# Optimization experiments

Measured on AMD Instinct MI355X. Metric: run time of the kernel, lower is better.

The kernel has to match this reference:

```python
"""One inference step (two trunk layers) of a hybrid recurrent decoder whose every layer is a single
mixer sub-layer made of four parallel head groups: S5 | HGRN2 | GLA | RetNet, each widened with a SiLU gate path.
The prompt group and the sample group share the same weights.

Inputs:
  x_prompt (BATCH, SEQ, D_MODEL), x_sample (DEC_BATCH, DEC_SEQ, D_MODEL)
  state_s5_re, state_s5_im : (DEPTH, DEC_BATCH, S5_GROUPS, S5_STATE)   complex S5 state (real / imag)
  state_hgrn               : (DEPTH, DEC_BATCH, HG_HEADS, HG_DK, HG_DV)
  state_gla                : (DEPTH, DEC_BATCH, GLA_HEADS, GLA_DK, GLA_DV)
  state_ret                : (DEPTH, DEC_BATCH, RET_HEADS, RET_DK, RET_DV)
  weights stacked over DEPTH (see setup_inputs).
Output tuple:
  (y_prompt (BATCH, SEQ, D_MODEL), y_sample (DEC_BATCH, DEC_SEQ, D_MODEL),
   new_s5_re_p, new_s5_im_p, new_hgrn_p, new_gla_p, new_ret_p      -- leading dims (DEPTH, BATCH),
   new_s5_re_s, new_s5_im_s, new_hgrn_s, new_gla_s, new_ret_s      -- leading dims (DEPTH, DEC_BATCH))
"""
import math
import jax
import jax.numpy as jnp
from jax import lax
import numpy as np

D_MODEL = 1024
BATCH = 8
SEQ = 2048
DEPTH = 2
DEC_BATCH = 128
DEC_SEQ = 1
PAST_LEN = 16384

MIX_WIDTH = D_MODEL
BRANCH = MIX_WIDTH // 4
S5_CH = 16
S5_GROUPS = BRANCH // S5_CH
S5_STATE = 64
HG_HEADS = 4
HG_DK = BRANCH // HG_HEADS
HG_DV = BRANCH // HG_HEADS
GLA_HEADS = 4
GLA_DK = BRANCH // (2 * GLA_HEADS)
GLA_DV = BRANCH // GLA_HEADS
GLA_LOWRANK = 16
GLA_TAU = 16.0
RET_HEADS = 4
RET_DK = BRANCH // (2 * RET_HEADS)
RET_DV = BRANCH // RET_HEADS
GATED_CHUNK = 16
RET_CHUNK = 64
ROPE_BASE = 10000.0
EPS = 1e-6
SPLIT_WIDTHS = (BRANCH, BRANCH,
                BRANCH, BRANCH, BRANCH, BRANCH,
                GLA_HEADS * GLA_DK, GLA_HEADS * GLA_DK, BRANCH, GLA_LOWRANK, BRANCH,
                RET_HEADS * RET_DK, RET_HEADS * RET_DK, BRANCH, BRANCH)
N_IN = sum(SPLIT_WIDTHS)


def rmsnorm(x, w):
    xf = x.astype(jnp.float32)
    y = xf * lax.rsqrt(jnp.mean(xf * xf, axis=-1, keepdims=True) + EPS)
    return (y * w.astype(jnp.float32)).astype(x.dtype)


def split_heads(t, n_heads):
    b, l, w = t.shape
    return t.reshape(b, l, n_heads, w // n_heads).transpose(0, 2, 1, 3)


def merge_heads(t):
    b, h, l, d = t.shape
    return t.transpose(0, 2, 1, 3).reshape(b, l, h * d)


def head_rmsnorm(o, g):
    h, d = o.shape[1], o.shape[3]
    y = o * lax.rsqrt(jnp.mean(o * o, axis=-1, keepdims=True) + EPS)
    return y * g.astype(jnp.float32).reshape(h, 1, d)


def head_layernorm(o, g):
    h, d = o.shape[1], o.shape[3]
    c = o - jnp.mean(o, axis=-1, keepdims=True)
    y = c * lax.rsqrt(jnp.mean(c * c, axis=-1, keepdims=True) + EPS)
    return y * g.astype(jnp.float32).reshape(h, 1, d)


def rotary(t, pos):
    half = t.shape[-1] // 2
    inv = ROPE_BASE ** (-jnp.arange(half, dtype=jnp.float32) / half)
    ang = pos.astype(jnp.float32)[:, None] * inv[None, :]
    cos, sin = jnp.cos(ang), jnp.sin(ang)
    t1, t2 = t[..., :half], t[..., half:]
    return jnp.concatenate([t1 * cos - t2 * sin, t1 * sin + t2 * cos], axis=-1)


def s5_branch(u, s0_re, s0_im, lam_re, lam_im, log_step, b_re, b_im, c_re, c_im, d_skip, w_glu):
    bn, l, _ = u.shape
    uf = u.reshape(bn, l, S5_GROUPS, S5_CH)
    lr = lam_re.astype(jnp.float32)
    li = lam_im.astype(jnp.float32)
    step = jnp.exp(log_step.astype(jnp.float32))[:, None]
    mag = jnp.exp(lr * step)
    ab_re = mag * jnp.cos(li * step)
    ab_im = mag * jnp.sin(li * step)
    den = lr * lr + li * li
    nr = ab_re - 1.0
    f_re = (nr * lr + ab_im * li) / den
    f_im = (ab_im * lr - nr * li) / den
    br = b_re.astype(jnp.float32)
    bi = b_im.astype(jnp.float32)
    bb_re = f_re[..., None] * br - f_im[..., None] * bi
    bb_im = f_re[..., None] * bi + f_im[..., None] * br
    bu_re = jnp.einsum('blgc,gpc->blgp', uf, bb_re)
    bu_im = jnp.einsum('blgc,gpc->blgp', uf, bb_im)
    a_re = jnp.broadcast_to(ab_re, bu_re.shape)
    a_im = jnp.broadcast_to(ab_im, bu_im.shape)

    def combine(e1, e2):
        a1r, a1i, b1r, b1i = e1
        a2r, a2i, b2r, b2i = e2
        return (a2r * a1r - a2i * a1i, a2r * a1i + a2i * a1r,
                a2r * b1r - a2i * b1i + b2r, a2r * b1i + a2i * b1r + b2i)

    _, _, s_re, s_im = lax.associative_scan(combine, (a_re, a_im, bu_re, bu_im), axis=1)
    t1 = jnp.arange(1, l + 1, dtype=jnp.float32)[:, None, None]
    pm = jnp.exp(lr * step * t1)
    pa = li * step * t1
    p_re = pm * jnp.cos(pa)
    p_im = pm * jnp.sin(pa)
    s0r = s0_re[:, None]
    s0i = s0_im[:, None]
    s_re = s_re + p_re * s0r - p_im * s0i
    s_im = s_im + p_re * s0i + p_im * s0r
    y = (jnp.einsum('blgp,gcp->blgc', s_re, c_re.astype(jnp.float32))
         - jnp.einsum('blgp,gcp->blgc', s_im, c_im.astype(jnp.float32))
         + uf * d_skip.astype(jnp.float32).reshape(S5_GROUPS, S5_CH))
    y = jax.nn.gelu(y.reshape(bn, l, BRANCH))
    y = y * jax.nn.sigmoid(jnp.einsum('blc,cn->bln', y, w_glu.astype(jnp.float32)))
    return y, s_re[:, -1], s_im[:, -1]


def gated_chunk_scan(q, k, v, g, s0):
    bn, h, l, dk = q.shape
    dv = v.shape[-1]
    c = math.gcd(l, GATED_CHUNK)
    n = l // c
    causal = jnp.tril(jnp.ones((c, c), dtype=bool))[:, :, None]

    def to_chunks(t):
        return jnp.moveaxis(t.reshape(bn, h, n, c, t.shape[-1]), 2, 0)

    def step(S, inp):
        qc, kc, vc, gc = inp
        b = jnp.cumsum(gc, axis=2)
        diff = b[:, :, :, None, :] - b[:, :, None, :, :]
        w = jnp.where(causal, jnp.exp(jnp.where(causal, diff, 0.0)), 0.0)
        att = jnp.einsum('bhtk,bhsk,bhtsk->bhts', qc, kc, w)
        o = (jnp.einsum('bhtk,bhkv->bhtv', qc * jnp.exp(b), S)
             + jnp.einsum('bhts,bhsv->bhtv', att, vc))
        b_last = b[:, :, -1:, :]
        S = (S * jnp.exp(b_last)[:, :, 0, :, None]
             + jnp.einsum('bhsk,bhsv->bhkv', kc * jnp.exp(b_last - b), vc))
        return S, o

    S, o = lax.scan(step, s0, (to_chunks(q), to_chunks(k), to_chunks(v), to_chunks(g)))
    return jnp.moveaxis(o, 0, 2).reshape(bn, h, l, dv), S


def retention_chunk_scan(q, k, v, s0):
    bn, h, l, dk = q.shape
    dv = v.shape[-1]
    c = math.gcd(l, RET_CHUNK)
    n = l // c
    log_gamma = jnp.log1p(-jnp.exp2(-5.0 - jnp.arange(h, dtype=jnp.float32)))
    idx = jnp.arange(c, dtype=jnp.float32)
    rel = idx[:, None] - idx[None, :]
    causal = rel >= 0
    decay = jnp.where(causal, jnp.exp(jnp.where(causal, rel, 0.0)[None] * log_gamma[:, None, None]), 0.0)
    inner = jnp.exp((idx[None, :] + 1.0) * log_gamma[:, None])
    kdec = jnp.exp((c - 1.0 - idx[None, :]) * log_gamma[:, None])
    cdec = jnp.exp(c * log_gamma)

    def to_chunks(t):
        return jnp.moveaxis(t.reshape(bn, h, n, c, t.shape[-1]), 2, 0)

    def step(S, inp):
        qc, kc, vc = inp
        o_inter = jnp.einsum('bhtk,bhkv->bhtv', qc, S) * inner[None, :, :, None]
        scores = jnp.einsum('bhtk,bhsk->bhts', qc, kc) * decay[None]
        o = o_inter + jnp.einsum('bhts,bhsv->bhtv', scores, vc)
        S = (S * cdec[None, :, None, None]
             + jnp.einsum('bhsk,bhsv->bhkv', kc * kdec[None, :, :, None], vc))
        return S, o

    S, o = lax.scan(step, s0, (to_chunks(q), to_chunks(k), to_chunks(v)))
    return jnp.moveaxis(o, 0, 2).reshape(bn, h, l, dv), S


def mixer_layer(x, pos, s5_re0, s5_im0, hg0, gla0, ret0, lb, p):
    f32 = jnp.float32
    h = rmsnorm(x, p['norm_w'])
    proj = jnp.einsum('bld,dn->bln', h, p['w_in']).astype(f32)
    offs = [int(o) for o in np.cumsum(SPLIT_WIDTHS)[:-1]]
    (s5_u, s5_z, hg_q, hg_f, hg_i, hg_z, gla_q, gla_k, gla_v, gla_lr, gla_z,
     ret_q, ret_k, ret_v, ret_z) = jnp.split(proj, offs, axis=-1)

    y_s5, s5_re, s5_im = s5_branch(s5_u, s5_re0.astype(f32), s5_im0.astype(f32), p['s5_lam_re'], p['s5_lam_im'],
                                   p['s5_log_step'], p['s5_b_re'], p['s5_b_im'], p['s5_c_re'], p['s5_c_im'],
                                   p['s5_d'], p['s5_w_glu'])

    lbh = lb.reshape(HG_HEADS, 1, HG_DK)
    log_f = jnp.logaddexp(jnp.log(lbh), jnp.log1p(-lbh) + jax.nn.log_sigmoid(split_heads(hg_f, HG_HEADS)))
    o_hg, hg_new = gated_chunk_scan(split_heads(hg_q, HG_HEADS), -jnp.expm1(log_f),
                                    split_heads(hg_i, HG_HEADS), log_f, hg0.astype(f32))
    y_hg = merge_heads(head_rmsnorm(o_hg, p['hgrn_norm_w']))

    g_gla = jax.nn.log_sigmoid(jnp.einsum('blr,rn->bln', gla_lr, p['gla_w_gate_up'].astype(f32))
                               + p['gla_b_gate'].astype(f32)) / GLA_TAU
    o_gla, gla_new = gated_chunk_scan(split_heads(gla_q, GLA_HEADS) * GLA_DK ** -0.5,
                                      split_heads(gla_k, GLA_HEADS), split_heads(gla_v, GLA_HEADS),
                                      split_heads(g_gla, GLA_HEADS), gla0.astype(f32))
    y_gla = merge_heads(head_rmsnorm(o_gla, p['gla_norm_w']))

    rq = rotary(split_heads(ret_q, RET_HEADS), pos)
    rk = rotary(split_heads(ret_k, RET_HEADS), pos) * RET_DK ** -0.5
    o_ret, ret_new = retention_chunk_scan(rq, rk, split_heads(ret_v, RET_HEADS), ret0.astype(f32))
    y_ret = merge_heads(head_layernorm(o_ret, p['ret_norm_w']))

    mix = jnp.concatenate([y_s5 * jax.nn.silu(s5_z), y_hg * jax.nn.silu(hg_z),
                           y_gla * jax.nn.silu(gla_z), y_ret * jax.nn.silu(ret_z)], axis=-1)
    out = jnp.einsum('bln,nd->bld', mix, p['w_out'].astype(f32))
    return x + out.astype(x.dtype), (s5_re, s5_im, hg_new, gla_new, ret_new)


def setup_inputs(seed: int = 0) -> dict:
    key = jax.random.key(seed)
    ks = jax.random.split(key, 26)
    f32 = jnp.float32
    nrm = lambda k, s, sc: jax.random.normal(k, s, f32) * sc
    lam_re = -0.5 * jnp.exp(nrm(ks[14], (DEPTH, S5_GROUPS, S5_STATE), 0.05))
    lam_im = math.pi * jnp.arange(S5_STATE, dtype=f32)[None, None, :] + nrm(ks[15], (DEPTH, S5_GROUPS, S5_STATE), 0.05)
    log_step = math.log(1e-3) + jax.random.uniform(ks[16], (DEPTH, S5_GROUPS), f32) * (math.log(1e-1) - math.log(1e-3))
    return {
        'x_prompt': nrm(ks[0], (BATCH, SEQ, D_MODEL), 1.0),
        'x_sample': nrm(ks[1], (DEC_BATCH, DEC_SEQ, D_MODEL), 1.0),
        'state_s5_re': nrm(ks[2], (DEPTH, DEC_BATCH, S5_GROUPS, S5_STATE), 0.5),
        'state_s5_im': nrm(ks[3], (DEPTH, DEC_BATCH, S5_GROUPS, S5_STATE), 0.5),
        'state_hgrn': nrm(ks[4], (DEPTH, DEC_BATCH, HG_HEADS, HG_DK, HG_DV), 0.3),
        'state_gla': nrm(ks[5], (DEPTH, DEC_BATCH, GLA_HEADS, GLA_DK, GLA_DV), 0.3),
        'state_ret': nrm(ks[6], (DEPTH, DEC_BATCH, RET_HEADS, RET_DK, RET_DV), 0.3),
        'norm_w': 1.0 + nrm(ks[7], (DEPTH, D_MODEL), 0.02),
        'final_norm_w': 1.0 + nrm(ks[8], (D_MODEL,), 0.02),
        'w_in': nrm(ks[9], (DEPTH, D_MODEL, N_IN), D_MODEL ** -0.5),
        'w_out': nrm(ks[10], (DEPTH, MIX_WIDTH, D_MODEL), MIX_WIDTH ** -0.5),
        's5_lam_re': lam_re,
        's5_lam_im': lam_im,
        's5_log_step': log_step,
        's5_b_re': nrm(ks[11], (DEPTH, S5_GROUPS, S5_STATE, S5_CH), (2 * S5_CH) ** -0.5),
        's5_b_im': nrm(ks[12], (DEPTH, S5_GROUPS, S5_STATE, S5_CH), (2 * S5_CH) ** -0.5),
        's5_c_re': nrm(ks[13], (DEPTH, S5_GROUPS, S5_CH, S5_STATE), (2 * S5_STATE) ** -0.5),
        's5_c_im': nrm(ks[17], (DEPTH, S5_GROUPS, S5_CH, S5_STATE), (2 * S5_STATE) ** -0.5),
        's5_d': nrm(ks[18], (DEPTH, BRANCH), 1.0),
        's5_w_glu': nrm(ks[19], (DEPTH, BRANCH, BRANCH), BRANCH ** -0.5),
        'hgrn_lb_logits': nrm(ks[20], (DEPTH, HG_HEADS * HG_DK), 1.0),
        'hgrn_norm_w': 1.0 + nrm(ks[21], (DEPTH, BRANCH), 0.02),
        'gla_w_gate_up': nrm(ks[22], (DEPTH, GLA_LOWRANK, GLA_HEADS * GLA_DK), GLA_LOWRANK ** -0.5),
        'gla_b_gate': nrm(ks[23], (DEPTH, GLA_HEADS * GLA_DK), 0.1),
        'gla_norm_w': 1.0 + nrm(ks[24], (DEPTH, BRANCH), 0.02),
        'ret_norm_w': 1.0 + nrm(ks[25], (DEPTH, BRANCH), 0.02),
    }


def reference(x_prompt, x_sample, state_s5_re, state_s5_im, state_hgrn, state_gla, state_ret,
              norm_w, final_norm_w, w_in, w_out, s5_lam_re, s5_lam_im, s5_log_step,
              s5_b_re, s5_b_im, s5_c_re, s5_c_im, s5_d, s5_w_glu, hgrn_lb_logits, hgrn_norm_w,
              gla_w_gate_up, gla_b_gate, gla_norm_w, ret_norm_w):
    f32 = jnp.float32
    bp, lp = x_prompt.shape[0], x_prompt.shape[1]
    ls = x_sample.shape[1]
    pos_p = jnp.arange(lp)
    pos_s = PAST_LEN + jnp.arange(ls)
    lb_all = jnp.cumsum(jax.nn.softmax(hgrn_lb_logits.astype(f32), axis=0), axis=0)
    lb_all = lb_all - lb_all[0:1]

    xp, xs = x_prompt, x_sample
    new_p = ([], [], [], [], [])
    new_s = ([], [], [], [], [])
    for l in range(DEPTH):
        p = {
            'norm_w': norm_w[l], 'w_in': w_in[l], 'w_out': w_out[l],
            's5_lam_re': s5_lam_re[l], 's5_lam_im': s5_lam_im[l], 's5_log_step': s5_log_step[l],
            's5_b_re': s5_b_re[l], 's5_b_im': s5_b_im[l], 's5_c_re': s5_c_re[l], 's5_c_im': s5_c_im[l],
            's5_d': s5_d[l], 's5_w_glu': s5_w_glu[l], 'hgrn_norm_w': hgrn_norm_w[l],
            'gla_w_gate_up': gla_w_gate_up[l], 'gla_b_gate': gla_b_gate[l], 'gla_norm_w': gla_norm_w[l],
            'ret_norm_w': ret_norm_w[l],
        }
        xp, st_p = mixer_layer(xp, pos_p,
                               jnp.zeros((bp, S5_GROUPS, S5_STATE), f32), jnp.zeros((bp, S5_GROUPS, S5_STATE), f32),
                               jnp.zeros((bp, HG_HEADS, HG_DK, HG_DV), f32),
                               jnp.zeros((bp, GLA_HEADS, GLA_DK, GLA_DV), f32),
                               jnp.zeros((bp, RET_HEADS, RET_DK, RET_DV), f32),
                               lb_all[l], p)
        xs, st_s = mixer_layer(xs, pos_s, state_s5_re[l], state_s5_im[l], state_hgrn[l], state_gla[l],
                               state_ret[l], lb_all[l], p)
        for i in range(5):
            new_p[i].append(st_p[i])
            new_s[i].append(st_s[i])
    y_prompt = rmsnorm(xp, final_norm_w)
    y_sample = rmsnorm(xs, final_norm_w)
    return (y_prompt, y_sample,
            jnp.stack(new_p[0]), jnp.stack(new_p[1]), jnp.stack(new_p[2]), jnp.stack(new_p[3]), jnp.stack(new_p[4]),
            jnp.stack(new_s[0]), jnp.stack(new_s[1]), jnp.stack(new_s[2]), jnp.stack(new_s[3]), jnp.stack(new_s[4]))
```

## Files before the change

kernel.hip:

```cpp
#include <hip/hip_runtime.h>
#include <cstdio>
#include <cstdint>
namespace pg8 {
#define PG8_LAS __attribute__((address_space(3)))
typedef unsigned short bf16_t;
typedef short bf16x8 __attribute__((ext_vector_type(8)));
typedef float f32x4 __attribute__((ext_vector_type(4)));
typedef unsigned u32x4 __attribute__((ext_vector_type(4)));
constexpr int BM = 256, BK = 64, HALF = 128, HTB = HALF * BK * 2  , STAGE_BYTES = 8 * HTB, NXCD = 8, WGM = 8;

__host__ __device__ __forceinline__ int lds_byte(int r, int c) { const int st = (r >> 4) * 2 + (c >> 5), rr = r & 15, cc = c & 31, ob = rr * 64 + cc * 2; return st * 1024 + (ob ^ (((ob >> 9) & 1) << 5)); }
__host__ __device__ __forceinline__ void stage_rc(int b, int& R, int& C) { const int st = b / 1024, sb = b % 1024, swz = sb ^ (((sb >> 9) & 1) << 5); R = (st >> 1) * 16 + swz / 64; C = (st & 1) * 32 + (swz % 64) / 2; }
__host__ __device__ __forceinline__ int perm32(int rho) { const int n = rho >> 4, i = rho & 15; return 8 * (i >> 2) + 4 * n + (i & 3); }

struct Unit { int pm, pn; };
struct Gemm { const bf16_t* A; const bf16_t* Bt; int M, N, K; };

struct StaticOrder {
    int nM, nN, nwg, G, c;
    __host__ __device__ __forceinline__ void init(int M, int N, int G_, int c_) { nM = M / BM; nN = N / BM; nwg = nM * nN; G = G_; c = c_; }
    __host__ __device__ __forceinline__ bool next(int i, Unit& u) const {
        const long L = (long)i * G + c; if (L >= nwg) return false;
        int wgid = (int)L; { const int q = nwg / NXCD, r = nwg % NXCD, xcd = wgid % NXCD, off = wgid / NXCD; wgid = (xcd < r ? xcd * (q + 1) : r * (q + 1) + (xcd - r) * q) + off; }
        const int nig = WGM * nN, gid = wgid / nig, fm = gid * WGM, gsz = (nM - fm) < WGM ? (nM - fm) : WGM;
        u.pm = fm + ((wgid % nig) % gsz); u.pn = (wgid % nig) / gsz; return true;
    }
    __device__ __forceinline__ void a_ready(const Unit&) const {}
    __device__ __forceinline__ void done(const Unit&) const {}
};
__device__ __forceinline__ unsigned cvt_pk_bf16(float lo, float hi) { unsigned r; asm volatile("v_cvt_pk_bf16_f32 %0, %1, %2" : "=v"(r) : "v"(lo), "v"(hi)); return r; }
template <class Epi, class Sched, bool ALIGN_EPI = false, bool SP2 = false>
__device__ __forceinline__ void gemm_phase(PG8_LAS unsigned char* lds, const Gemm g, const Sched& S, const Epi& E) {
    int tid_ = threadIdx.x; asm volatile("" : "+v"(tid_)); const int tid = tid_, wid = __builtin_amdgcn_readfirstlane(tid >> 6), lane = tid & 63, wr = wid >> 2, wc = wid & 3, fr = lane & 15, fq = lane >> 4;
    const int K = g.K, nt = K / BK;
    unsigned voffA[2], voffB[2];
#pragma unroll
    for (int i = 0; i < 2; ++i) { int R, C; stage_rc(tid * 16 + i * 8192, R, C); const int Rb = Epi::PERM ? ((R & ~31) + perm32(R & 31)) : R;
        voffA[i] = (unsigned)(R * K + C) * 2u; voffB[i] = (unsigned)(Rb * K + C) * 2u; }
    const size_t kstep = (size_t)(BK * 2);
    const size_t hstep = (size_t)HALF * K * 2;
    const size_t tstep = 2 * hstep;
    const unsigned ldsw = (unsigned)wid * 1024u;
    const int aoff = lds_byte(wr * 64 + fr, fq * 8), boff = lds_byte(wc * 32 + fr, fq * 8);
#define PG8_SA(b, h) (((b) * 2 + (h)) * HTB)
#define PG8_SB(b, h) ((4 + (b) * 2 + (h)) * HTB)
#define PG8_STAGE(bufoff, gbase, voff) do { _Pragma("unroll") for (int _i = 0; _i < 2; ++_i) \
        __builtin_amdgcn_global_load_lds((const unsigned*)((const char*)(gbase) + (voff)[_i]), (PG8_LAS unsigned*)(lds + (bufoff) + ldsw + _i * 8192), 16, 0, 0); } while (0)
#define PG8_LDA(dst, b, h) do { _Pragma("unroll") for (int m = 0; m < 4; ++m) _Pragma("unroll") for (int k = 0; k < 2; ++k) dst[m][k] = *(const PG8_LAS bf16x8*)(lds + PG8_SA(b, h) + aoff + m * 2048 + k * 1024); } while (0)
#define PG8_LDB(dst, b, h) do { _Pragma("unroll") for (int n = 0; n < 2; ++n) _Pragma("unroll") for (int k = 0; k < 2; ++k) dst[n][k] = *(const PG8_LAS bf16x8*)(lds + PG8_SB(b, h) + boff + n * 2048 + k * 1024); } while (0)
#define PG8_MMA(ai, bj, At, Bt) do { __builtin_amdgcn_s_setprio(1); _Pragma("unroll") for (int m = 0; m < 4; ++m) _Pragma("unroll") for (int n = 0; n < 2; ++n) _Pragma("unroll") for (int k = 0; k < 2; ++k) \
        acc[ai][bj][m][n] = __builtin_amdgcn_mfma_f32_16x16x32_bf16(Bt[n][k], At[m][k], acc[ai][bj][m][n], 0, 0, 0); __builtin_amdgcn_s_setprio(0); } while (0)
#define PG8_WAIT_V(n) asm volatile("s_waitcnt vmcnt(" #n ")" ::: "memory")
#define PG8_WAIT_L(n) asm volatile("s_waitcnt lgkmcnt(" #n ")" ::: "memory")
#define PG8_BAR __builtin_amdgcn_s_barrier()
#define PG8_SCHED __builtin_amdgcn_sched_barrier(0)
    Unit cur, nxt; int ui = 0;
    if (!S.next(0, cur)) return;
    f32x4 acc[2][2][4][2];
#pragma unroll
    for (int a = 0; a < 2; ++a)
#pragma unroll
        for (int b = 0; b < 2; ++b)
#pragma unroll
            for (int m = 0; m < 4; ++m)
#pragma unroll
                for (int n = 0; n < 2; ++n) acc[a][b][m][n] = (f32x4){0.f, 0.f, 0.f, 0.f};
    bf16x8 At[4][2], B0[2][2], B1[2][2];
    const char* cA = (const char*)g.A + (size_t)cur.pm * tstep; const char* cB = (const char*)g.Bt + (size_t)cur.pn * tstep;
    S.a_ready(cur);
    if constexpr (SP2) {
        PG8_STAGE(PG8_SB(0, 0), cB, voffB); PG8_STAGE(PG8_SB(0, 1), cB + hstep, voffB); PG8_STAGE(PG8_SA(0, 0), cA, voffA); PG8_STAGE(PG8_SA(0, 1), cA + hstep, voffA);
        if (wr == 1) PG8_BAR;
        PG8_WAIT_V(2); PG8_BAR;
        PG8_STAGE(PG8_SB(1, 0), cB + kstep, voffB); PG8_STAGE(PG8_SA(1, 0), cA + kstep, voffA); PG8_STAGE(PG8_SB(1, 1), cB + hstep + kstep, voffB);
        PG8_WAIT_V(6); PG8_BAR;
    } else {
        PG8_STAGE(PG8_SB(0, 0), cB, voffB); PG8_STAGE(PG8_SA(0, 0), cA, voffA); PG8_STAGE(PG8_SB(0, 1), cB + hstep, voffB); PG8_STAGE(PG8_SA(0, 1), cA + hstep, voffA);
        if (wr == 1) PG8_BAR;
        PG8_WAIT_V(4); PG8_BAR;
        PG8_STAGE(PG8_SB(1, 0), cB + kstep, voffB); PG8_STAGE(PG8_SA(1, 0), cA + kstep, voffA); PG8_STAGE(PG8_SB(1, 1), cB + hstep + kstep, voffB);
        PG8_WAIT_V(6); PG8_BAR;
    }
    for (;;) {
        const bool has_next = S.next(ui + 1, nxt);
        const char* nA = has_next ? (const char*)g.A + (size_t)nxt.pm * tstep : cA; const char* nB = has_next ? (const char*)g.Bt + (size_t)nxt.pn * tstep : cB;
        for (int t = 0; t < nt; t += 2) {
            const bool last = (t == nt - 2);
            const char* a1 = cA + (size_t)(t + 1) * kstep;
            const char* a2 = last ? nA : cA + (size_t)(t + 2) * kstep; const char* b2 = last ? nB : cB + (size_t)(t + 2) * kstep;
            const char* a3 = a2 + kstep; const char* b3 = b2 + kstep;
            if (last && has_next) S.a_ready(nxt);
            if constexpr (SP2) {
            PG8_LDB(B0, 0, 0); PG8_LDB(B1, 0, 1); PG8_SCHED; PG8_LDA(At, 0, 0); PG8_STAGE(PG8_SA(1, 1), a1 + hstep, voffA);
            PG8_WAIT_V(8); PG8_WAIT_L(0); PG8_BAR; PG8_MMA(0, 0, At, B0); PG8_MMA(0, 1, At, B1); PG8_BAR; PG8_SCHED;
            PG8_LDA(At, 0, 1); PG8_STAGE(PG8_SB(0, 0), b2, voffB); PG8_STAGE(PG8_SB(0, 1), b2 + hstep, voffB); PG8_STAGE(PG8_SA(0, 0), a2, voffA);
            PG8_WAIT_V(8); PG8_WAIT_L(0); PG8_BAR; PG8_MMA(1, 0, At, B0); PG8_MMA(1, 1, At, B1); PG8_BAR; PG8_SCHED;
            PG8_LDB(B0, 1, 0); PG8_LDB(B1, 1, 1); PG8_SCHED; PG8_LDA(At, 1, 0); PG8_STAGE(PG8_SA(0, 1), a2 + hstep, voffA);
            PG8_WAIT_V(8); PG8_WAIT_L(0); PG8_BAR; PG8_MMA(0, 0, At, B0); PG8_MMA(0, 1, At, B1); PG8_BAR; PG8_SCHED;
            PG8_LDA(At, 1, 1); PG8_STAGE(PG8_SB(1, 0), b3, voffB); PG8_STAGE(PG8_SB(1, 1), b3 + hstep, voffB); PG8_STAGE(PG8_SA(1, 0), a3, voffA);
            PG8_WAIT_V(8); PG8_WAIT_L(0); PG8_BAR; PG8_MMA(1, 0, At, B0); PG8_MMA(1, 1, At, B1); PG8_BAR; PG8_SCHED;
            } else {
            PG8_LDB(B0, 0, 0); PG8_SCHED; PG8_LDA(At, 0, 0); PG8_STAGE(PG8_SA(1, 1), a1 + hstep, voffA);
            PG8_WAIT_L(8); PG8_BAR; PG8_WAIT_L(0); PG8_MMA(0, 0, At, B0); PG8_BAR; PG8_SCHED;
            PG8_LDB(B1, 0, 1); PG8_STAGE(PG8_SB(0, 0), b2, voffB);
            PG8_BAR; PG8_WAIT_L(0); PG8_MMA(0, 1, At, B1); PG8_BAR;
            PG8_LDA(At, 0, 1); PG8_STAGE(PG8_SA(0, 0), a2, voffA);
            PG8_BAR; PG8_WAIT_L(0); PG8_MMA(1, 0, At, B0); PG8_BAR; PG8_SCHED;
            PG8_STAGE(PG8_SB(0, 1), b2 + hstep, voffB);
            PG8_WAIT_V(6); PG8_BAR; PG8_MMA(1, 1, At, B1); PG8_BAR;
            PG8_LDB(B0, 1, 0); PG8_SCHED; PG8_LDA(At, 1, 0); PG8_STAGE(PG8_SA(0, 1), a2 + hstep, voffA);
            PG8_WAIT_L(8); PG8_BAR; PG8_WAIT_L(0); PG8_MMA(0, 0, At, B0); PG8_BAR; PG8_SCHED;
            PG8_LDB(B1, 1, 1); PG8_STAGE(PG8_SB(1, 0), b3, voffB);
            PG8_BAR; PG8_WAIT_L(0); PG8_MMA(0, 1, At, B1); PG8_BAR;
            PG8_LDA(At, 1, 1); PG8_STAGE(PG8_SA(1, 0), a3, voffA);
            PG8_BAR; PG8_WAIT_L(0); PG8_MMA(1, 0, At, B0); PG8_BAR; PG8_SCHED;
            PG8_STAGE(PG8_SB(1, 1), b3 + hstep, voffB);
            PG8_WAIT_V(6); PG8_BAR; PG8_MMA(1, 1, At, B1); PG8_BAR;
            }
        }
        if constexpr (ALIGN_EPI) { if (wr == 0) PG8_BAR; }
        if constexpr (!Epi::AFTER_DRAIN) { E(acc, cur, wr, wc, fr, fq); S.done(cur); }
        if (!has_next) break;
#pragma unroll
        for (int a = 0; a < 2; ++a)
#pragma unroll
            for (int b = 0; b < 2; ++b)
#pragma unroll
                for (int m = 0; m < 4; ++m)
#pragma unroll
                    for (int n = 0; n < 2; ++n) acc[a][b][m][n] = (f32x4){0.f, 0.f, 0.f, 0.f};
        cur = nxt; cA = nA; cB = nB; ++ui;
        if constexpr (ALIGN_EPI) { if (wr == 1) PG8_BAR; }
    }
    PG8_WAIT_V(0);
    if constexpr (!ALIGN_EPI) { if (wr == 0) PG8_BAR; }
    PG8_BAR;
    if constexpr (Epi::AFTER_DRAIN) { E.fused(acc, cur, wr, wc, fr, fq, lds, wid, lane); S.done(cur); }
#undef PG8_SA
#undef PG8_SB
#undef PG8_STAGE
#undef PG8_LDA
#undef PG8_LDB
#undef PG8_MMA
#undef PG8_WAIT_V
#undef PG8_WAIT_L
#undef PG8_BAR
#undef PG8_SCHED
}
}

#ifndef MK_N_LAUNCHES
#define MK_N_LAUNCHES 1
#endif
constexpr int N_PHASES = 12;
#ifndef DUP_MASK
#define DUP_MASK 0
#endif
#define NREP(k) ((((DUP_MASK) >> (k)) & 1) ? 2 : 1)
constexpr int N_LAUNCHES = MK_N_LAUNCHES;
constexpr int NWAVES = 8;
constexpr int DM = 1024, NBATCH = 8, SEQ = 2048, TP = NBATCH * SEQ, NS = 128, TT = TP + NS;
constexpr int NPROJ = 3072;
constexpr int NIN = 3088;
constexpr int CH = 64, NCH = SEQ / CH, NBC = NBATCH * NCH;
constexpr float EPS = 1e-6f;
constexpr int POS_S = 16384;
constexpr int C_S5U = 0, C_S5Z = 256, C_HGQ = 512, C_HGF = 768, C_HGI = 1024, C_HGZ = 1280, C_GLQ = 1536, C_GLK = 1664, C_GLV = 1792, C_GLZ = 2048, C_RTQ = 2304, C_RTK = 2432, C_RTV = 2560, C_RTZ = 2816;
enum { I_XP = 0, I_XS, I_S5RE, I_S5IM, I_SHG, I_SGLA, I_SRET, I_NORMW, I_FNORMW, I_WIN, I_WOUT, I_LAMRE, I_LAMIM, I_LOGSTEP, I_BRE, I_BIM, I_CRE, I_CIM, I_S5D, I_WGLU, I_LBLOG, I_HGNW, I_GLWUP, I_GLB, I_GLNW, I_RTNW, N_INPUTS };
constexpr size_t O_YP = 0, O_YS = O_YP + (size_t)TP * DM, O_S5RE_P = O_YS + (size_t)NS * DM, O_S5IM_P = O_S5RE_P + 2 * 8 * 1024, O_HG_P = O_S5IM_P + 2 * 8 * 1024,
    O_GLA_P = O_HG_P + 2 * 8 * 16384, O_RET_P = O_GLA_P + 2 * 8 * 8192, O_S5RE_S = O_RET_P + 2 * 8 * 8192, O_S5IM_S = O_S5RE_S + 2 * 128 * 1024, O_HG_S = O_S5IM_S + 2 * 128 * 1024,
    O_GLA_S = O_HG_S + (size_t)2 * 128 * 16384, O_RET_S = O_GLA_S + (size_t)2 * 128 * 8192, O_END = O_RET_S + (size_t)2 * 128 * 8192;

constexpr size_t MiB = 1u << 20;
constexpr size_t WS_CTL = 0, CTL_ZERO_BYTES = 64 * 1024;
constexpr size_t WS_WIN = 2 * MiB;
constexpr size_t WS_WOUT = 14 * MiB;
constexpr size_t WS_WLR = 18 * MiB;
constexpr size_t WS_WGLU = WS_WLR + 64 * 1024;
constexpr size_t WS_BBT = WS_WGLU + 256 * 1024;
constexpr size_t WS_CCN = WS_BBT + 128 * 1024;
constexpr size_t WS_S5A = WS_CCN + 128 * 1024;
constexpr size_t WS_LB = WS_S5A + 32 * 1024;
constexpr size_t WS_ROT = WS_LB + 4 * 1024;
constexpr size_t WS_XB = 20 * MiB;
constexpr size_t WS_ROWSS = 53 * MiB;
constexpr size_t WS_ROWSS_S = WS_ROWSS + (size_t)TP * 16 * 4;
constexpr size_t WS_GG = 224 * MiB;
constexpr size_t WS_PROJ = 57 * MiB;
constexpr size_t WS_MIX = 154 * MiB;
constexpr size_t WS_SLOC = 187 * MiB;
constexpr size_t WS_DEC = 219 * MiB;
constexpr size_t WS_S5LOC = 220 * MiB;
constexpr size_t WS_END = 233 * MiB;
static_assert(WS_ROT + 2 * 2048 * 16 * 4 + 256 <= WS_XB && WS_XB + (size_t)TT * DM * 2 <= WS_ROWSS && WS_ROWSS_S + 128 * 32 * 4 <= WS_PROJ, "ws map");
static_assert(WS_PROJ + (size_t)TT * NPROJ * 2 <= WS_MIX && WS_MIX + (size_t)TT * DM * 2 <= WS_SLOC && WS_SLOC + (size_t)NBC * 32768 * 4 <= WS_DEC && WS_DEC + (size_t)NBC * 512 * 4 <= WS_S5LOC && WS_S5LOC + (size_t)NBC * 2048 * 4 <= WS_GG && WS_GG + (size_t)TT * 128 * 4 <= WS_END, "ws map");
constexpr int CW_BAR = 4096;

constexpr int RING_BYTES = 131072;
constexpr int LDSCTL_OFF = RING_BYTES, MISC_OFF = LDSCTL_OFF + 320;
constexpr int LDS_BYTES = 147456;

#define LAS __attribute__((address_space(3)))
typedef unsigned short bf16;
typedef short bf16x8 __attribute__((ext_vector_type(8)));
typedef short bf16x4 __attribute__((ext_vector_type(4)));
typedef float f32x4 __attribute__((ext_vector_type(4)));
typedef float f32x2 __attribute__((ext_vector_type(2)));
typedef float f32x16 __attribute__((ext_vector_type(16)));
typedef unsigned u32x4 __attribute__((ext_vector_type(4)));
typedef unsigned u32x2 __attribute__((ext_vector_type(2)));
#define RLX_AGENT __ATOMIC_RELAXED, __HIP_MEMORY_SCOPE_AGENT
#define LDS_WAIT() asm volatile("s_waitcnt lgkmcnt(0)" ::: "memory")
#define VM_WAIT() asm volatile("s_waitcnt vmcnt(0)" ::: "memory")

__device__ __forceinline__ void bsync() { __builtin_amdgcn_fence(__ATOMIC_RELEASE, "workgroup"); __builtin_amdgcn_s_barrier(); __builtin_amdgcn_fence(__ATOMIC_ACQUIRE, "workgroup"); }
__device__ __forceinline__ unsigned f2bf(float f) { unsigned u = __builtin_bit_cast(unsigned, f); return (u + 0x7fffu + ((u >> 16) & 1u)) >> 16; }
__device__ __forceinline__ unsigned pk2(float lo, float hi) { return f2bf(lo) | (f2bf(hi) << 16); }
__device__ __forceinline__ float bf2f(short b) { return __builtin_bit_cast(float, ((unsigned)(unsigned short)b) << 16); }
__device__ __forceinline__ u32x4 pack8(const float* v) { u32x4 w; w.x = pk2(v[0], v[1]); w.y = pk2(v[2], v[3]); w.z = pk2(v[4], v[5]); w.w = pk2(v[6], v[7]); return w; }
__device__ __forceinline__ float rcpf_(float x) { return __builtin_amdgcn_rcpf(x); }
__device__ __forceinline__ float sigmoidf_(float x) { return rcpf_(1.0f + __expf(-x)); }
__device__ __forceinline__ float siluf_(float x) { return x * rcpf_(1.0f + __expf(-x)); }
__device__ __forceinline__ float logsigmoidf_(float x) { return fminf(x, 0.f) - __logf(1.0f + __expf(-fabsf(x))); }
__device__ __forceinline__ float gelu_tanh(float x) { const float u = 0.7978845608028654f * (x + 0.044715f * x * x * x); return x * rcpf_(1.0f + __expf(-2.0f * u)); }
__device__ __forceinline__ float wave_sum(float v) {
#pragma unroll
    for (int o = 1; o < 64; o <<= 1) v += __shfl_xor(v, o);
    return v;
}

#define XB_TMO      128
#define XB_XCNT(j)  (256  + 64 * (j))
#define XB_XSUB(j)  (1280 + 64 * (j))
#define XB_XGEN(j)  (2304 + 64 * (j))
#define XB_TOP      3328
#define XB_TOPGEN   3392
#define XCD_BAR_WORDS 3456
#define XB_SPIN_CAP (1u << 18)
__device__ __forceinline__ unsigned xb_ld(unsigned* p)              { return __hip_atomic_load(p, __ATOMIC_RELAXED, __HIP_MEMORY_SCOPE_AGENT); }
__device__ __forceinline__ unsigned xb_add(unsigned* p, unsigned v) { return __hip_atomic_fetch_add(p, v, __ATOMIC_RELAXED, __HIP_MEMORY_SCOPE_AGENT); }
__device__ __forceinline__ unsigned xb_xcc_id() { return (unsigned)__builtin_amdgcn_s_getreg((3 << 11) | 20) & 0xFu; }
#define XB_SPIN(cond, bar) do { unsigned _sp = 0; while (cond) { __builtin_amdgcn_s_sleep(1); \
    if ((++_sp & 255u) == 0u) { if (xb_ld(&(bar)[XB_TMO])) break; if (_sp > XB_SPIN_CAP) { atomicAdd(&(bar)[XB_TMO], 1u); break; } } } } while (0)
struct XcdBarrier { unsigned* bar; unsigned x; volatile LAS unsigned* st; };
__device__ __forceinline__ XcdBarrier xcd_barrier_post(unsigned* bar, volatile LAS unsigned* st) {
    XcdBarrier b; b.bar = bar; b.x = xb_xcc_id(); b.st = st;
    if (threadIdx.x == 0) (void)xb_add(&bar[XB_XCNT(b.x)], 1u);
    return b;
}
__device__ __forceinline__ void xcd_barrier_complete(unsigned* bar, unsigned x, unsigned& nloc, unsigned& nx) {
    const unsigned G = gridDim.x * gridDim.y * gridDim.z;
    unsigned sum, cnt, mine, sp = 0u;
    for (;;) {
        sum = 0u; cnt = 0u; mine = 0u;
#pragma unroll
        for (unsigned j = 0; j < 16; ++j) { const unsigned c = xb_ld(&bar[XB_XCNT(j)]); sum += c; cnt += (c > 0u) ? 1u : 0u; mine = (j == x) ? c : mine; }
        if (sum == G) break;
        __builtin_amdgcn_s_sleep(1);
        if ((++sp & 255u) == 0u) { if (xb_ld(&bar[XB_TMO])) break; if (sp > XB_SPIN_CAP) { atomicAdd(&bar[XB_TMO], 1u); break; } }
    }
    nloc = mine > 0u ? mine : 1u; nx = cnt > 0u ? cnt : 1u;
}
__device__ __forceinline__ void xcd_barrier(const XcdBarrier& b) {
    asm volatile("s_waitcnt vmcnt(0)" ::: "memory");
    bsync();
    if (threadIdx.x == 0) {
        unsigned* bar = b.bar;
        __builtin_amdgcn_s_waitcnt(0);
        unsigned nloc = b.st[0], nx = b.st[1];
        if (nloc == 0u) { xcd_barrier_complete(bar, b.x, nloc, nx); b.st[0] = nloc; b.st[1] = nx; }
        const unsigned old = xb_add(&bar[XB_XSUB(b.x)], 1u);
        const unsigned gen = old / nloc;
        if (old + 1u == (gen + 1u) * nloc) {
            __builtin_amdgcn_fence(__ATOMIC_RELEASE, "agent");
            asm volatile("s_waitcnt vmcnt(0)" ::: "memory");
            const unsigned og = xb_add(&bar[XB_TOP], 1u);
            const unsigned tg = og / nx;
            if (og + 1u == (tg + 1u) * nx) xb_add(&bar[XB_TOPGEN], 1u);
            else XB_SPIN(xb_ld(&bar[XB_TOPGEN]) == tg, bar);
            __builtin_amdgcn_fence(__ATOMIC_ACQUIRE, "agent");
            xb_add(&bar[XB_XGEN(b.x)], 1u);
            asm volatile("s_waitcnt vmcnt(0)" ::: "memory");
        } else {
            XB_SPIN(xb_ld(&bar[XB_XGEN(b.x)]) == gen, bar);
            __builtin_amdgcn_fence(__ATOMIC_ACQUIRE, "agent");
            asm volatile("s_waitcnt vmcnt(0)" ::: "memory");
        }
    }
    bsync();
}

struct Args { const float* in[N_INPUTS]; float* out; unsigned char* ws; int ph_lo, ph_hi, li, pad; };
#define KARG (F.kp)
#define INP(i) ((const float*)KARG->in[i])
#define OUTP ((float*)KARG->out)
#define WSP ((unsigned char*)KARG->ws)
#define P_WIN ((bf16*)(WSP + WS_WIN))
#define P_WOUT ((bf16*)(WSP + WS_WOUT))
#define P_WLR ((bf16*)(WSP + WS_WLR))
#define P_WGLU ((bf16*)(WSP + WS_WGLU))
#define P_BBT ((bf16*)(WSP + WS_BBT))
#define P_CCN ((bf16*)(WSP + WS_CCN))
#define P_XB ((bf16*)(WSP + WS_XB))
#define P_PROJ ((bf16*)(WSP + WS_PROJ))
#define P_MIX ((bf16*)(WSP + WS_MIX))
#define P_S5A ((float*)(WSP + WS_S5A))
#define P_LB ((float*)(WSP + WS_LB))
#define P_ROT ((float*)(WSP + WS_ROT))
#define P_ROWSS ((float*)(WSP + WS_ROWSS))
#define P_ROWSS_S ((float*)(WSP + WS_ROWSS_S))
#define P_GG ((float*)(WSP + WS_GG))
#define P_SLOC ((float*)(WSP + WS_SLOC))
#define P_DEC ((float*)(WSP + WS_DEC))
#define P_S5LOC ((float*)(WSP + WS_S5LOC))
typedef const __attribute__((address_space(4))) Args* KargPtr;
struct Frame { LAS unsigned char* lds; int tid, lane, wave, G, bid; KargPtr kp; };
__device__ __forceinline__ Frame fresh(const Frame& F0) {
    Frame R; R.lds = F0.lds; int t = F0.tid; asm volatile("" : "+v"(t)); R.tid = t; R.lane = t & 63; R.wave = __builtin_amdgcn_readfirstlane(t >> 6);
    int g = F0.G, b = F0.bid; asm volatile("" : "+s"(g), "+s"(b)); R.G = g; R.bid = b;
    KargPtr p = F0.kp; asm volatile("" : "+s"(p)); R.kp = p; return R;
}

namespace pg8 {
struct EpiProj {
    static constexpr bool PERM = true, AFTER_DRAIN = false;
    bf16_t* O; const float* rowss;
    __device__ __forceinline__ void operator()(const f32x4 (&acc)[2][2][4][2], const Unit& u, int wr, int wc, int fr, int fq) const {
        const int row0 = u.pm * BM + wr * 64 + fr, col0 = u.pn * BM + wc * 32 + 8 * fq;
#pragma unroll
        for (int ai = 0; ai < 2; ++ai)
#pragma unroll
            for (int m = 0; m < 4; ++m) {
                const int row = row0 + ai * HALF + m * 16;
                const f32x4* rp = (const f32x4*)(rowss + (size_t)row * 16);
                const f32x4 p0 = rp[0], p1 = rp[1], p2 = rp[2], p3 = rp[3];
                const float ss = ((p0[0] + p0[1]) + (p0[2] + p0[3])) + ((p1[0] + p1[1]) + (p1[2] + p1[3])) + ((p2[0] + p2[1]) + (p2[2] + p2[3])) + ((p3[0] + p3[1]) + (p3[2] + p3[3]));
                const float rstd = 1.0f / sqrtf(ss * (1.0f / 1024.0f) + 1e-6f);
                bf16_t* rowp = O + (size_t)row * 3072 + col0;
#pragma unroll
                for (int bj = 0; bj < 2; ++bj) { const f32x4 v0 = acc[ai][bj][m][0] * rstd, v1 = acc[ai][bj][m][1] * rstd;
                    u32x4 w; w.x = cvt_pk_bf16(v0[0], v0[1]); w.y = cvt_pk_bf16(v0[2], v0[3]); w.z = cvt_pk_bf16(v1[0], v1[1]); w.w = cvt_pk_bf16(v1[2], v1[3]);
                    *(u32x4*)(rowp + bj * HALF) = w; }
            }
    }
};
struct EpiRes {
    static constexpr bool PERM = false, AFTER_DRAIN = false;
    const float* base; float* xo; bf16_t* xb; float* rowss;
    __device__ __forceinline__ void operator()(const f32x4 (&acc)[2][2][4][2], const Unit& u, int wr, int wc, int fr, int fq) const {
        const int row0 = u.pm * BM + wr * 64 + fr, col0 = u.pn * BM + wc * 32 + 4 * fq;
#pragma unroll
        for (int ai = 0; ai < 2; ++ai)
#pragma unroll
            for (int m = 0; m < 4; ++m) {
                const int row = row0 + ai * HALF + m * 16; const size_t off = (size_t)row * 1024 + col0; float ss = 0.f;
#pragma unroll
                for (int bj = 0; bj < 2; ++bj)
#pragma unroll
                    for (int n = 0; n < 2; ++n) { const f32x4 bs = *(const f32x4*)(base + off + bj * HALF + n * 16); const f32x4 o = bs + acc[ai][bj][m][n];
                        *(f32x4*)(xo + off + bj * HALF + n * 16) = o; ss += (o[0] * o[0] + o[1] * o[1]) + (o[2] * o[2] + o[3] * o[3]);
                        if (xb) { typedef unsigned u32x2v __attribute__((ext_vector_type(2))); u32x2v w; w.x = cvt_pk_bf16(o[0], o[1]); w.y = cvt_pk_bf16(o[2], o[3]); *(u32x2v*)(xb + off + bj * HALF + n * 16) = w; } }
                ss += __shfl_xor(ss, 16); ss += __shfl_xor(ss, 32);
                if (fq == 0) rowss[(size_t)row * 16 + u.pn * 4 + wc] = ss;
                asm volatile("" ::: "memory");
            }
    }
};
}

__device__ __forceinline__ f32x4 tile16(const LAS bf16* A, int lda, const LAS bf16* Bt, int ldb, int K, int lane) {
    const LAS bf16* ap = A + (lane & 15) * lda + 8 * (lane >> 4);
    const LAS bf16* bp = Bt + (lane & 15) * ldb + 8 * (lane >> 4);
    f32x4 acc = {0.f, 0.f, 0.f, 0.f};
    for (int k0 = 0; k0 < K; k0 += 32) {
        const bf16x8 a = *(const LAS bf16x8*)(ap + k0), b = *(const LAS bf16x8*)(bp + k0);
        acc = __builtin_amdgcn_mfma_f32_16x16x32_bf16(a, b, acc, 0, 0, 0);
    }
    return acc;
}

template <int NT>
__device__ __forceinline__ void small_unit(const bf16* A, const bf16* Bt, int wave, int lane, f32x4 (&acc)[NT]) {
    const bf16* ap = A + (size_t)(16 * wave + (lane & 15)) * 1024 + 8 * (lane >> 4);
    const bf16* bp = Bt + (size_t)(lane & 15) * 1024 + 8 * (lane >> 4);
#pragma unroll
    for (int n = 0; n < NT; ++n) acc[n] = (f32x4){0.f, 0.f, 0.f, 0.f};
#pragma unroll 8
    for (int ks = 0; ks < 32; ++ks) {
        const bf16x8 a = *(const bf16x8*)(ap + 32 * ks);
#pragma unroll
        for (int n = 0; n < NT; ++n) { const bf16x8 b = *(const bf16x8*)(bp + (size_t)n * 16 * 1024 + 32 * ks); acc[n] = __builtin_amdgcn_mfma_f32_16x16x32_bf16(b, a, acc[n], 0, 0, 0); }
    }
}

__device__ __forceinline__ void p0_transpose_item(const float* W, int ldw, int k0, int nsrc0, const float* ks, bf16* WT, int ldt, int ndst0, int nkeep, LAS float* scr, int lane) {
#pragma unroll 8
    for (int i = 0; i < 32; ++i) { const int kk = 2 * i + (lane >> 5); float v = W[(size_t)(k0 + kk) * ldw + nsrc0 + (lane & 31)]; if (ks) v *= ks[k0 + kk]; scr[kk * 33 + (lane & 31)] = v; }
    LDS_WAIT();
    const int c = lane & 7;
#pragma unroll
    for (int j = 0; j < 4; ++j) { const int n = (lane >> 3) + 8 * j; const LAS float* s = scr + (8 * c) * 33 + n;
        u32x4 o; o.x = pk2(s[0 * 33], s[1 * 33]); o.y = pk2(s[2 * 33], s[3 * 33]); o.z = pk2(s[4 * 33], s[5 * 33]); o.w = pk2(s[6 * 33], s[7 * 33]);
        if (n < nkeep) *(u32x4*)(WT + (size_t)(ndst0 + n) * ldt + k0 + 8 * c) = o; }
    LDS_WAIT();
}

__device__ __forceinline__ void p0_prologue(const Frame& F0, int parts) {
    const Frame F = fresh(F0);
    LAS float* scr = (LAS float*)(F.lds + F.wave * 16384);
    const int gw = F.bid * NWAVES + F.wave, NGW = F.G * NWAVES, lane = F.lane;
    constexpr int I_IN = 16 * 96, I_LRI = 16, I_OUT = 16 * 32, I_GLU = 4 * 8, PER_L = I_IN + I_LRI + I_OUT + I_GLU;
    if (parts & 1)
    for (int it = gw; it < 2 * PER_L; it += NGW) {
        const int l = it / PER_L; int r = it % PER_L;
        const float* win = INP(I_WIN) + (size_t)l * 1024 * NIN; const float* nw = INP(I_NORMW) + l * 1024;
        if (r < I_IN) { const int kb = r / 96, nb = r % 96, n0 = 32 * nb, ns = n0 < 2048 ? n0 : n0 + 16;
            p0_transpose_item(win, NIN, 64 * kb, ns, nw, P_WIN + (size_t)l * NPROJ * 1024, 1024, n0, 32, scr, lane); continue; } r -= I_IN;
        if (r < I_LRI) { p0_transpose_item(win, NIN, 64 * r, 2048, nw, P_WLR + (size_t)l * 16 * 1024, 1024, 0, 16, scr, lane); continue; } r -= I_LRI;
        if (r < I_OUT) { const int kb = r / 32, nb = r % 32;
            p0_transpose_item(INP(I_WOUT) + (size_t)l * 1024 * 1024, 1024, 64 * kb, 32 * nb, nullptr, P_WOUT + (size_t)l * 1024 * 1024, 1024, 32 * nb, 32, scr, lane); continue; } r -= I_OUT;
        { const int kb = r / 8, nb = r % 8;
            p0_transpose_item(INP(I_WGLU) + (size_t)l * 256 * 256, 256, 64 * kb, 32 * nb, nullptr, P_WGLU + (size_t)l * 256 * 256, 256, 32 * nb, 32, scr, lane); }
    }
    if (parts & 2)
    for (int m = gw; m < TT; m += NGW) {
        const float* xrow = m < TP ? INP(I_XP) + (size_t)m * DM : INP(I_XS) + (size_t)(m - TP) * DM;
        const f32x4* xr = (const f32x4*)xrow + lane;
        f32x4 v[4]; float s = 0.f;
#pragma unroll
        for (int j = 0; j < 4; ++j) { v[j] = xr[64 * j]; s += (v[j][0] * v[j][0] + v[j][1] * v[j][1]) + (v[j][2] * v[j][2] + v[j][3] * v[j][3]); }
        s = wave_sum(s);
        u32x2* o8 = (u32x2*)(P_XB + (size_t)m * DM) + lane;
#pragma unroll
        for (int j = 0; j < 4; ++j) { u32x2 w; w.x = pk2(v[j][0], v[j][1]); w.y = pk2(v[j][2], v[j][3]); o8[64 * j] = w; }
        if (m < TP) { if (lane < 16) P_ROWSS[(size_t)m * 16 + lane] = lane == 0 ? s : 0.f; }
        else { if (lane < 32) P_ROWSS_S[(size_t)(m - TP) * 32 + lane] = lane == 0 ? s : 0.f; }
    }
    const int gt = F.bid * 512 + F.tid, NGT = F.G * 512;
    if (parts & 4)
    for (int i = gt; i < 2 * 16 * 64; i += NGT) {
        const int l = i >> 10, g = (i >> 6) & 15, p = i & 63;
        const float lr = INP(I_LAMRE)[i], li = INP(I_LAMIM)[i], step = expf(INP(I_LOGSTEP)[l * 16 + g]);
        const float mag = expf(lr * step), are = mag * cosf(li * step), aim = mag * sinf(li * step);
        const float den = lr * lr + li * li, nr = are - 1.0f;
        const float fre = (nr * lr + aim * li) / den, fim = (aim * lr - nr * li) / den;
        const float m64 = expf(lr * step * 64.f), a64r = m64 * cosf(li * step * 64.f), a64i = m64 * sinf(li * step * 64.f);
        float* sa = P_S5A + (size_t)i * 4; sa[0] = are; sa[1] = aim; sa[2] = a64r; sa[3] = a64i;
        const float* bre = INP(I_BRE) + (size_t)i * 16; const float* bim = INP(I_BIM) + (size_t)i * 16;
        bf16* bb = P_BBT + (size_t)(l * 16 + g) * 128 * 16;
        for (int c = 0; c < 16; ++c) { const float br = bre[c], bi = bim[c];
            bb[(p) * 16 + c] = (bf16)f2bf(fre * br - fim * bi); bb[(64 + p) * 16 + c] = (bf16)f2bf(fre * bi + fim * br); }
        const float* cre = INP(I_CRE) + (size_t)(l * 16 + g) * 16 * 64; const float* cim = INP(I_CIM) + (size_t)(l * 16 + g) * 16 * 64;
        bf16* cc = P_CCN + (size_t)(l * 16 + g) * 16 * 128;
        for (int c = 0; c < 16; ++c) { cc[c * 128 + p] = (bf16)f2bf(cre[c * 64 + p]); cc[c * 128 + 64 + p] = (bf16)f2bf(-cim[c * 64 + p]); }
    }
    if (parts & 4)
    for (int i = gt; i < 256; i += NGT) { const float l0 = INP(I_LBLOG)[i], l1 = INP(I_LBLOG)[256 + i]; P_LB[i] = 0.f; P_LB[256 + i] = 1.0f / (1.0f + expf(l0 - l1)); }
    if (parts & 4)
    for (int i = gt; i < 2049 * 16; i += NGT) { const int pos = i >> 4, j = i & 15; const float inv = powf(10000.0f, -(float)j / 16.0f);
        const float ang = (pos < 2048 ? (float)pos : (float)POS_S) * inv; P_ROT[i] = cosf(ang); P_ROT[2049 * 16 + i] = sinf(ang); }
}

__device__ __forceinline__ float rstd_prompt(const Frame& F, int row) {
    const f32x4* rp = (const f32x4*)(P_ROWSS + (size_t)row * 16); const f32x4 p0 = rp[0], p1 = rp[1], p2 = rp[2], p3 = rp[3];
    const float ss = ((p0[0] + p0[1]) + (p0[2] + p0[3])) + ((p1[0] + p1[1]) + (p1[2] + p1[3])) + ((p2[0] + p2[1]) + (p2[2] + p2[3])) + ((p3[0] + p3[1]) + (p3[2] + p3[3]));
    return 1.0f / sqrtf(ss * (1.0f / 1024.0f) + EPS);
}
__device__ __forceinline__ float rstd_sample(const Frame& F, int srow) {
    const f32x4* rp = (const f32x4*)(P_ROWSS_S + (size_t)srow * 32); float ss = 0.f;
#pragma unroll
    for (int i = 0; i < 8; ++i) { const f32x4 p = rp[i]; ss += (p[0] + p[1]) + (p[2] + p[3]); }
    return 1.0f / sqrtf(ss * (1.0f / 1024.0f) + EPS);
}
constexpr int N_G1_SMALL = 129 + 96;
__device__ __forceinline__ void g1_small_unit(const Frame& F0, int l, int u) {
    const Frame F = fresh(F0);
    const int wave = F.wave, lane = F.lane, r = lane & 15, q = lane >> 4;
    if (u <= 128) {
        const int row0 = u * 128;
        f32x4 acc[1];
        small_unit<1>(P_XB + (size_t)row0 * 1024, P_WLR + (size_t)l * 16 * 1024, wave, lane, acc);
        const int row = row0 + 16 * wave + r;
        const float rs = row < TP ? rstd_prompt(F, row) : rstd_sample(F, row - TP);
        float lrv[16];
#pragma unroll
        for (int qq = 0; qq < 4; ++qq)
#pragma unroll
            for (int rr = 0; rr < 4; ++rr) lrv[4 * qq + rr] = __shfl(acc[0][rr] * rs, r + 16 * qq);
        const float* wup = INP(I_GLWUP) + (size_t)l * 16 * 128 + 32 * q; const float* bg = INP(I_GLB) + l * 128 + 32 * q;
        float* gout = P_GG + (size_t)row * 128 + 32 * q;
#pragma unroll 2
        for (int jc = 0; jc < 8; ++jc) { f32x4 a4 = *(const f32x4*)(bg + 4 * jc);
#pragma unroll
            for (int rr = 0; rr < 16; ++rr) a4 += *(const f32x4*)(wup + rr * 128 + 4 * jc) * lrv[rr];
            f32x4 g4;
#pragma unroll
            for (int j = 0; j < 4; ++j) g4[j] = logsigmoidf_(a4[j]) * (1.0f / 16.0f);
            *(f32x4*)(gout + 4 * jc) = g4; }
    } else {
        const int c0 = (u - 129) * 32;
        f32x4 acc[2];
        small_unit<2>(P_XB + (size_t)TP * 1024, P_WIN + (size_t)l * NPROJ * 1024 + (size_t)c0 * 1024, wave, lane, acc);
        const int srow = 16 * wave + r; const float rs = rstd_sample(F, srow);
#pragma unroll
        for (int n = 0; n < 2; ++n) { const f32x4 v = acc[n] * rs; u32x2 w; w.x = pk2(v[0], v[1]); w.y = pk2(v[2], v[3]);
            *(u32x2*)(P_PROJ + (size_t)(TP + srow) * NPROJ + c0 + 16 * n + 4 * q) = w; }
    }
}
__device__ __forceinline__ void g2_small_unit(const Frame& F0, int l, int u) {
    const Frame F = fresh(F0);
    const int wave = F.wave, lane = F.lane, r = lane & 15, q = lane >> 4, c0 = u * 32;
    f32x4 acc[2];
    small_unit<2>(P_MIX + (size_t)TP * 1024, P_WOUT + (size_t)l * 1024 * 1024 + (size_t)c0 * 1024, wave, lane, acc);
    const int srow = 16 * wave + r;
    const float* base = (l == 0 ? INP(I_XS) : OUTP + O_YS) + (size_t)srow * 1024;
    float* xo = OUTP + O_YS + (size_t)srow * 1024; float ss = 0.f;
#pragma unroll
    for (int n = 0; n < 2; ++n) { const int c = c0 + 16 * n + 4 * q; const f32x4 o = *(const f32x4*)(base + c) + acc[n];
        *(f32x4*)(xo + c) = o; ss += (o[0] * o[0] + o[1] * o[1]) + (o[2] * o[2] + o[3] * o[3]);
        if (l == 0) { u32x2 w; w.x = pk2(o[0], o[1]); w.y = pk2(o[2], o[3]); *(u32x2*)(P_XB + (size_t)(TP + srow) * 1024 + c) = w; } }
    ss += __shfl_xor(ss, 16); ss += __shfl_xor(ss, 32);
    if (q == 0) P_ROWSS_S[(size_t)srow * 32 + u] = ss;
}

__device__ __forceinline__ f32x4 tile16T(const LAS bf16* A, int lda, const LAS bf16* Bt, int ldb, int K, int lane) {
    const LAS bf16* ap = A + (lane & 15) * lda + 8 * (lane >> 4);
    const LAS bf16* bp = Bt + (lane & 15) * ldb + 8 * (lane >> 4);
    f32x4 acc = {0.f, 0.f, 0.f, 0.f};
    for (int k0 = 0; k0 < K; k0 += 32) {
        const bf16x8 a = *(const LAS bf16x8*)(ap + k0), b = *(const LAS bf16x8*)(bp + k0);
        acc = __builtin_amdgcn_mfma_f32_16x16x32_bf16(b, a, acc, 0, 0, 0);
    }
    return acc;
}
template <int BR, int PH>
__device__ __forceinline__ void att_item(const Frame& F0, int l, int b, int ch, int h) {
    const Frame F = fresh(F0);
    constexpr int DK = (BR == 0) ? 64 : 32, NG = DK / 8, KS = DK + 64, NWV = DK / 8, RPW = 64 / NWV;
    constexpr int QOFF = BR == 0 ? C_HGQ : (BR == 1 ? C_GLQ : C_RTQ), KOFF = BR == 0 ? C_HGF : (BR == 1 ? C_GLK : C_RTK), VOFF = BR == 0 ? C_HGI : (BR == 1 ? C_GLV : C_RTV), ZOFF = BR == 0 ? C_HGZ : (BR == 1 ? C_GLZ : C_RTZ);
    constexpr int SOFF = BR == 0 ? 0 : (BR == 1 ? 16384 : 24576), DOFF = BR == 0 ? 0 : (BR == 1 ? 256 : 384);
    LAS unsigned char* L = F.lds;
    LAS float* WT = (LAS float*)(L + 0);
    LAS float* PART = (LAS float*)(L + 2048);
    LAS bf16* A1 = (LAS bf16*)(L + 4096);
    LAS bf16* B1 = (LAS bf16*)(L + 21504);
    LAS bf16* QH = (LAS bf16*)(L + 38912);
    LAS bf16* KH = (LAS bf16*)(L + 48128);
    LAS bf16* KT = (LAS bf16*)(L + 71168);
    LAS bf16* VT = (LAS bf16*)(L + 80384);
    const int tid = F.tid, lane = F.lane, wave = F.wave;
    const size_t row0 = (size_t)b * SEQ + (size_t)ch * CH;
    const bf16* proj = P_PROJ;
    const bool act = tid < 64 * NG;
    const int t = tid / NG, kg = tid % NG;
    const int tv = tid >> 3, vg = tid & 7;
    bf16x8 q8 = {}, k8 = {}, qp8 = {}, kp8 = {}; f32x4 g0 = {}, g1 = {}, rc0 = {}, rc1 = {}, rs0 = {}, rs1 = {}, lb0 = {}, lb1 = {};
    if (act) {
        const bf16* pr = proj + (row0 + t) * NPROJ;
        q8 = *(const bf16x8*)(pr + QOFF + h * DK + 8 * kg); k8 = *(const bf16x8*)(pr + KOFF + h * DK + 8 * kg);
        if (BR == 0) { const f32x4* lbp = (const f32x4*)(P_LB + l * 256 + h * 64 + 8 * kg); lb0 = lbp[0]; lb1 = lbp[1]; }
        if (BR == 1) { const f32x4* gp = (const f32x4*)(P_GG + (row0 + t) * 128 + h * 32 + 8 * kg); g0 = gp[0]; g1 = gp[1]; }
        if (BR == 2) { qp8 = *(const bf16x8*)(pr + QOFF + h * 32 + 8 * (kg ^ 2)); kp8 = *(const bf16x8*)(pr + KOFF + h * 32 + 8 * (kg ^ 2));
            const int pos = ch * CH + t; const f32x4* rc = (const f32x4*)(P_ROT + (size_t)pos * 16 + 8 * (kg & 1)); const f32x4* rsn = (const f32x4*)(P_ROT + 2049 * 16 + (size_t)pos * 16 + 8 * (kg & 1));
            rc0 = rc[0]; rc1 = rc[1]; rs0 = rsn[0]; rs1 = rsn[1]; }
    }
    const bf16x8 vv = *(const bf16x8*)(proj + (row0 + tv) * NPROJ + VOFF + h * 64 + 8 * vg);
    float* sl = P_SLOC + ((size_t)(b * NCH + ch) * 32768 + SOFF + (size_t)h * DK * 64);
    constexpr int NSP = DK * 64 / 4 / 512;
    f32x4 sp4[NSP] = {};
    const int ti = wave >> 1, vj0 = 2 * (wave & 1), fr = lane & 15, fq = lane >> 4;
    bf16x4 z4[2] = {}; f32x4 nw4[2] = {};
    if (PH == 4) {
#pragma unroll
        for (int n = 0; n < NSP; ++n) sp4[n] = *(const f32x4*)(sl + 4 * (tid + 512 * n));
        const float* nw = INP(BR == 0 ? I_HGNW : (BR == 1 ? I_GLNW : I_RTNW)) + l * 256 + h * 64;
#pragma unroll
        for (int e = 0; e < 2; ++e) { z4[e] = *(const bf16x4*)(proj + (row0 + 16 * ti + fr) * NPROJ + ZOFF + h * 64 + 16 * (vj0 + e) + 4 * fq); nw4[e] = *(const f32x4*)(nw + 16 * (vj0 + e) + 4 * fq); }
    }
    float qv[8], kv[8], bt[8];
    if (act) {
        if (BR == 0) { const float lbv[8] = {lb0[0], lb0[1], lb0[2], lb0[3], lb1[0], lb1[1], lb1[2], lb1[3]};
#pragma unroll
            for (int j = 0; j < 8; ++j) { const float x = bf2f(k8[j]), lb = lbv[j], e = __expf(-x), sg = rcpf_(1.0f + e), f = lb + (1.0f - lb) * sg;
                bt[j] = fmaxf(__logf(f), -60.f); kv[j] = (1.0f - lb) * e * sg; qv[j] = bf2f(q8[j]); }
        } else if (BR == 1) { const float gg[8] = {g0[0], g0[1], g0[2], g0[3], g1[0], g1[1], g1[2], g1[3]};
#pragma unroll
            for (int j = 0; j < 8; ++j) { bt[j] = gg[j]; qv[j] = bf2f(q8[j]) * 0.17677669529663687f; kv[j] = bf2f(k8[j]); }
        } else { const float cs[8] = {rc0[0], rc0[1], rc0[2], rc0[3], rc1[0], rc1[1], rc1[2], rc1[3]}, sn[8] = {rs0[0], rs0[1], rs0[2], rs0[3], rs1[0], rs1[1], rs1[2], rs1[3]};
            const float lg = __logf(1.0f - exp2f(-5.0f - (float)h));
#pragma unroll
            for (int j = 0; j < 8; ++j) { const float a = bf2f(q8[j]), pq = bf2f(qp8[j]), bk = bf2f(k8[j]), pk = bf2f(kp8[j]);
                qv[j] = kg < 2 ? a * cs[j] - pq * sn[j] : pq * sn[j] + a * cs[j];
                kv[j] = (kg < 2 ? bk * cs[j] - pk * sn[j] : pk * sn[j] + bk * cs[j]) * 0.17677669529663687f; bt[j] = lg; }
        }
        const int tl = lane / NG;
#pragma unroll
        for (int d = 1; d < RPW; d <<= 1) {
#pragma unroll
            for (int j = 0; j < 8; ++j) { const float up = __shfl_up(bt[j], d * NG); if (tl >= d) bt[j] += up; } }
    }
    bsync();
    if (act && (lane / NG) == RPW - 1) { *(LAS f32x4*)(WT + wave * 64 + 8 * kg) = (f32x4){bt[0], bt[1], bt[2], bt[3]}; *(LAS f32x4*)(WT + wave * 64 + 8 * kg + 4) = (f32x4){bt[4], bt[5], bt[6], bt[7]}; }
    bsync();
    float Bv[4][8], bl[8];
    if (act) {
        float run[8];
#pragma unroll
        for (int j = 0; j < 8; ++j) { run[j] = 0.f; Bv[0][j] = 0.f; }
        float own[8];
#pragma unroll
        for (int j = 0; j < 8; ++j) own[j] = 0.f;
#pragma unroll
        for (int w2 = 0; w2 < NWV; ++w2) {
            if (w2 == wave) {
#pragma unroll
                for (int j = 0; j < 8; ++j) own[j] = run[j]; }
            if (w2 * RPW == 16) {
#pragma unroll
                for (int j = 0; j < 8; ++j) Bv[1][j] = run[j]; }
            if (w2 * RPW == 32) {
#pragma unroll
                for (int j = 0; j < 8; ++j) Bv[2][j] = run[j]; }
            if (w2 * RPW == 48) {
#pragma unroll
                for (int j = 0; j < 8; ++j) Bv[3][j] = run[j]; }
            const f32x4 w0 = *(const LAS f32x4*)(WT + w2 * 64 + 8 * kg), w1 = *(const LAS f32x4*)(WT + w2 * 64 + 8 * kg + 4);
            run[0] += w0[0]; run[1] += w0[1]; run[2] += w0[2]; run[3] += w0[3]; run[4] += w1[0]; run[5] += w1[1]; run[6] += w1[2]; run[7] += w1[3];
        }
#pragma unroll
        for (int j = 0; j < 8; ++j) { bl[j] = run[j]; bt[j] += own[j]; }
    }
    if (PH == 2) {
        if (act) {
#pragma unroll
            for (int j = 0; j < 8; ++j) KT[(8 * kg + j) * 72 + t] = (bf16)f2bf(kv[j] * __expf(bl[j] - bt[j]));
            if (t == 63) { float* dp = P_DEC + (size_t)(b * NCH + ch) * 512 + DOFF + h * DK + 8 * kg;
                *(f32x4*)dp = (f32x4){__expf(bl[0]), __expf(bl[1]), __expf(bl[2]), __expf(bl[3])}; *(f32x4*)(dp + 4) = (f32x4){__expf(bl[4]), __expf(bl[5]), __expf(bl[6]), __expf(bl[7])}; }
        }
#pragma unroll
        for (int j = 0; j < 8; ++j) VT[(8 * vg + j) * 72 + tv] = (bf16)vv[j];
        bsync();
        constexpr int NTL = (DK / 16) * 4;
        for (int T = wave; T < NTL; T += 8) { const int ki = T >> 2, vj = T & 3;
            const f32x4 d = tile16(KT + 16 * ki * 72, 72, VT + 16 * vj * 72, 72, 64, lane);
#pragma unroll
            for (int r = 0; r < 4; ++r) sl[(16 * ki + 4 * fq + r) * 64 + 16 * vj + fr] = d[r]; }
    } else {
        if (act) {
            const int it = t >> 4; float o8[8];
#pragma unroll
            for (int j = 0; j < 8; ++j) o8[j] = qv[j] * __expf(bt[j]);
            *(LAS u32x4*)(A1 + t * 136 + 8 * kg) = pack8(o8);
#pragma unroll
            for (int i = 0; i < 4; ++i) {
                if (i >= it) {
                    if (i == it) {
#pragma unroll
                        for (int j = 0; j < 8; ++j) o8[j] = qv[j] * __expf(bt[j] - Bv[i][j]);
                        *(LAS u32x4*)(QH + t * 72 + 8 * kg) = pack8(o8);
                    }
#pragma unroll
                    for (int j = 0; j < 8; ++j) o8[j] = kv[j] * __expf(fminf(Bv[i][j] - bt[j], 80.f));
                    *(LAS u32x4*)(KH + (8 * i * (i + 1) + t) * 72 + 8 * kg) = pack8(o8);
                }
            }
        }
#pragma unroll
        for (int j = 0; j < 8; ++j) B1[(8 * vg + j) * 136 + DK + tv] = (bf16)vv[j];
#pragma unroll
        for (int n = 0; n < NSP; ++n) { const int idx = 4 * (tid + 512 * n), k = idx >> 6, v = idx & 63;
#pragma unroll
            for (int j = 0; j < 4; ++j) B1[(v + j) * 136 + k] = (bf16)f2bf(sp4[n][j]); }
        bsync();
#pragma unroll
        for (int e = 0; e < 2; ++e) { const int T = 2 * wave + e, i = T >> 2, j = T & 3;
            f32x4 d = {0.f, 0.f, 0.f, 0.f};
            if (j <= i) d = tile16(QH + 16 * i * 72, 72, KH + (8 * i * (i + 1) + 16 * j) * 72, 72, DK, lane);
#pragma unroll
            for (int r = 0; r < 4; ++r) { const int tt = 4 * fq + r; const float val = (j < i || (j == i && fr <= tt)) ? d[r] : 0.f;
                A1[(16 * i + tt) * 136 + DK + 16 * j + fr] = (bf16)f2bf(val); } }
        bsync();
        f32x4 o[2];
#pragma unroll
        for (int e = 0; e < 2; ++e) o[e] = tile16T(A1 + 16 * ti * 136, 136, B1 + 16 * (vj0 + e) * 136, 136, KS, lane);
        float s1 = 0.f, s2 = 0.f;
#pragma unroll
        for (int e = 0; e < 2; ++e)
#pragma unroll
            for (int r = 0; r < 4; ++r) { s1 += o[e][r]; s2 += o[e][r] * o[e][r]; }
        s1 += __shfl_xor(s1, 16); s1 += __shfl_xor(s1, 32); s2 += __shfl_xor(s2, 16); s2 += __shfl_xor(s2, 32);
        if (fq == 0) *(LAS f32x2*)(PART + ((16 * ti + fr) * 2 + (wave & 1)) * 2) = (f32x2){s1, s2};
        bsync();
        {
            const f32x4 pp = *(const LAS f32x4*)(PART + (16 * ti + fr) * 4);
            const float S = pp[0] + pp[2], SS = pp[1] + pp[3];
            float mean = 0.f, var = SS * (1.0f / 64.0f);
            if (BR == 2) { mean = S * (1.0f / 64.0f); var -= mean * mean; }
            const float rstd = rsqrtf(fmaxf(var, 0.f) + EPS);
#pragma unroll
            for (int e = 0; e < 2; ++e) { float y[4];
#pragma unroll
                for (int r = 0; r < 4; ++r) y[r] = (o[e][r] - mean) * rstd * nw4[e][r] * siluf_(bf2f(z4[e][r]));
                u32x2 w; w.x = pk2(y[0], y[1]); w.y = pk2(y[2], y[3]);
                *(u32x2*)(P_MIX + (row0 + 16 * ti + fr) * 1024 + 256 * (BR + 1) + h * 64 + 16 * (vj0 + e) + 4 * fq) = w; }
        }
    }
}

__device__ __forceinline__ int s5idx(int t, int n) { return t * 128 + ((((n >> 3) ^ (t & 7))) << 3) + (n & 7); }
template <int PH>
__device__ __forceinline__ void s5_item(const Frame& F0, int l, int b, int ch) {
    const Frame F = fresh(F0);
    LAS unsigned char* L = F.lds;
    const int lane = F.lane, wave = F.wave;
    LAS bf16* SR = (LAS bf16*)(L + wave * 16384);
    const size_t row0 = (size_t)b * SEQ + (size_t)ch * CH;
    const bf16* proj = P_PROJ;
    bsync();
    f32x4 yacc[2][4];
#pragma unroll
    for (int rd = 0; rd < 2; ++rd) {
        const int g = wave + 8 * rd;
        const bf16* bbt = P_BBT + (size_t)(l * 16 + g) * 128 * 16;
#pragma unroll
        for (int tt = 0; tt < 2; ++tt) {
            const bf16x8 a = *(const bf16x8*)(proj + (row0 + 32 * tt + (lane & 31)) * NPROJ + C_S5U + 16 * g + 8 * (lane >> 5));
#pragma unroll
            for (int nn = 0; nn < 4; ++nn) {
                const bf16x8 bq = *(const bf16x8*)(bbt + (32 * nn + (lane & 31)) * 16 + 8 * (lane >> 5));
                f32x16 d;
#pragma unroll
                for (int i = 0; i < 16; ++i) d[i] = 0.f;
                d = __builtin_amdgcn_mfma_f32_32x32x16_bf16(a, bq, d, 0, 0, 0);
#pragma unroll
                for (int i = 0; i < 16; ++i) { const int tr = 32 * tt + (i & 3) + 8 * (i >> 2) + 4 * (lane >> 5), n = 32 * nn + (lane & 31); SR[s5idx(tr, n)] = (bf16)f2bf(d[i]); }
            }
        }
        LDS_WAIT();
        {
            const f32x4 av = *(const f32x4*)(P_S5A + (size_t)((l * 16 + g) * 64 + lane) * 4);
            const float ar = av[0], ai = av[1];
            float* s5l = P_S5LOC + ((size_t)(b * NCH + ch) * 16 + g) * 128 + 2 * lane;
            float sr = 0.f, si = 0.f;
            if (PH == 4) { const f32x2 s0 = *(const f32x2*)s5l; sr = s0[0]; si = s0[1]; }
            for (int t0 = 0; t0 < 64; t0 += 8) {
                float brv[8], biv[8];
#pragma unroll
                for (int u = 0; u < 8; ++u) { brv[u] = bf2f((short)SR[s5idx(t0 + u, lane)]); biv[u] = bf2f((short)SR[s5idx(t0 + u, 64 + lane)]); }
#pragma unroll
                for (int u = 0; u < 8; ++u) { const float nr = __builtin_fmaf(ar, sr, __builtin_fmaf(-ai, si, brv[u])), ni = __builtin_fmaf(ar, si, __builtin_fmaf(ai, sr, biv[u])); sr = nr; si = ni; brv[u] = nr; biv[u] = ni; }
                if (PH == 4) {
#pragma unroll
                    for (int u = 0; u < 8; ++u) { SR[s5idx(t0 + u, lane)] = (bf16)f2bf(brv[u]); SR[s5idx(t0 + u, 64 + lane)] = (bf16)f2bf(biv[u]); } }
            }
            if (PH == 2) *(f32x2*)s5l = (f32x2){sr, si};
        }
        if (PH == 4) {
            LDS_WAIT();
            const bf16* ccn = P_CCN + (size_t)(l * 16 + g) * 16 * 128;
            bf16x8 bfr[4];
#pragma unroll
            for (int ks = 0; ks < 4; ++ks) bfr[ks] = *(const bf16x8*)(ccn + (lane & 15) * 128 + 32 * ks + 8 * (lane >> 4));
#pragma unroll
            for (int ti = 0; ti < 4; ++ti) { f32x4 acc = {0.f, 0.f, 0.f, 0.f};
#pragma unroll
                for (int ks = 0; ks < 4; ++ks) { const bf16x8 afr = *(const LAS bf16x8*)(SR + s5idx(16 * ti + (lane & 15), 32 * ks + 8 * (lane >> 4)));
                    acc = __builtin_amdgcn_mfma_f32_16x16x32_bf16(bfr[ks], afr, acc, 0, 0, 0); }
                yacc[rd][ti] = acc; }
            LDS_WAIT();
        }
    }
    if (PH == 4) {
        bsync();
        LAS bf16* YB = (LAS bf16*)L;
#pragma unroll
        for (int rd = 0; rd < 2; ++rd) { const int g = wave + 8 * rd;
#pragma unroll
            for (int ti = 0; ti < 4; ++ti) { const int t = 16 * ti + (lane & 15), c0 = 16 * g + 4 * (lane >> 4);
                const bf16x4 u4 = *(const bf16x4*)(proj + (row0 + t) * NPROJ + C_S5U + c0);
                const f32x4 dsk = *(const f32x4*)(INP(I_S5D) + l * 256 + c0);
                float y[4];
#pragma unroll
                for (int j = 0; j < 4; ++j) y[j] = gelu_tanh(yacc[rd][ti][j] + dsk[j] * bf2f(u4[j]));
                u32x2 w; w.x = pk2(y[0], y[1]); w.y = pk2(y[2], y[3]);
                *(LAS u32x2*)(YB + t * 264 + c0) = w; } }
        bsync();
        const bf16* wg = P_WGLU + (size_t)l * 256 * 256;
#pragma unroll
        for (int nt = 0; nt < 2; ++nt) { const int ntile = 2 * wave + nt;
            f32x4 acc[4];
#pragma unroll
            for (int ti = 0; ti < 4; ++ti) acc[ti] = (f32x4){0.f, 0.f, 0.f, 0.f};
#pragma unroll 2
            for (int ks = 0; ks < 8; ++ks) {
                const bf16x8 bfr = *(const bf16x8*)(wg + (size_t)(16 * ntile + (lane & 15)) * 256 + 32 * ks + 8 * (lane >> 4));
#pragma unroll
                for (int ti = 0; ti < 4; ++ti) { const bf16x8 afr = *(const LAS bf16x8*)(YB + (16 * ti + (lane & 15)) * 264 + 32 * ks + 8 * (lane >> 4));
                    acc[ti] = __builtin_amdgcn_mfma_f32_16x16x32_bf16(bfr, afr, acc[ti], 0, 0, 0); }
            }
#pragma unroll
            for (int ti = 0; ti < 4; ++ti) {
                const int t = 16 * ti + (lane & 15), n0 = 16 * ntile + 4 * (lane >> 4);
                const bf16x4 y4 = *(const LAS bf16x4*)(YB + t * 264 + n0);
                const bf16x4 z4 = *(const bf16x4*)(proj + (row0 + t) * NPROJ + C_S5Z + n0);
                float o[4];
#pragma unroll
                for (int j = 0; j < 4; ++j) o[j] = bf2f(y4[j]) * sigmoidf_(acc[ti][j]) * siluf_(bf2f(z4[j]));
                u32x2 w; w.x = pk2(o[0], o[1]); w.y = pk2(o[2], o[3]);
                *(u32x2*)(P_MIX + (row0 + t) * 1024 + n0) = w; } }
    }
}

__device__ __forceinline__ void p3_carry(const Frame& F0, int l) {
    const Frame F = fresh(F0);
    const int gt = F.bid * 512 + F.tid, NGT = F.G * 512;
    for (int e = gt; e < NBATCH * 32768; e += NGT) {
        const int b = e >> 15, r = e & 32767;
        int di; size_t oo;
        if (r < 16384) { di = r >> 6; oo = O_HG_P + (size_t)(l * 8 + b) * 16384 + r; }
        else if (r < 24576) { di = 256 + ((r - 16384) >> 6); oo = O_GLA_P + (size_t)(l * 8 + b) * 8192 + (r - 16384); }
        else { di = 384 + ((r - 24576) >> 6); oo = O_RET_P + (size_t)(l * 8 + b) * 8192 + (r - 24576); }
        float* sp = P_SLOC + (size_t)b * NCH * 32768 + r; const float* dp = P_DEC + (size_t)b * NCH * 512 + di;
        float S = 0.f;
        for (int c0 = 0; c0 < NCH; c0 += 16) {
            float hv[16], dv[16];
#pragma unroll
            for (int c = 0; c < 16; ++c) { hv[c] = sp[(size_t)(c0 + c) * 32768]; dv[c] = dp[(size_t)(c0 + c) * 512]; }
#pragma unroll
            for (int c = 0; c < 16; ++c) { sp[(size_t)(c0 + c) * 32768] = S; S = dv[c] * S + hv[c]; }
        }
        OUTP[oo] = S;
    }
    for (int e = gt; e < NBATCH * 1024; e += NGT) {
        const int b = e >> 10, gp = e & 1023;
        const f32x4 av = *(const f32x4*)(P_S5A + (size_t)(l * 1024 + gp) * 4); const float a64r = av[2], a64i = av[3];
        float* sp = P_S5LOC + (size_t)b * NCH * 2048 + 2 * gp;
        float sr = 0.f, si = 0.f;
        for (int c = 0; c < NCH; ++c) { const f32x2 hv = *(const f32x2*)(sp + (size_t)c * 2048); *(f32x2*)(sp + (size_t)c * 2048) = (f32x2){sr, si};
            const float nr = a64r * sr - a64i * si + hv[0], ni = a64r * si + a64i * sr + hv[1]; sr = nr; si = ni; }
        OUTP[O_S5RE_P + (size_t)(l * 8 + b) * 1024 + gp] = sr; OUTP[O_S5IM_P + (size_t)(l * 8 + b) * 1024 + gp] = si;
    }
}

template <int BR>
__device__ __forceinline__ void samp_att_item(const Frame& F0, int l, int sb, int h) {
    const Frame F = fresh(F0);
    constexpr int DK = (BR == 0) ? 64 : 32, KPS = DK / 8;
    constexpr int QOFF = BR == 0 ? C_HGQ : (BR == 1 ? C_GLQ : C_RTQ), KOFF = BR == 0 ? C_HGF : (BR == 1 ? C_GLK : C_RTK), VOFF = BR == 0 ? C_HGI : (BR == 1 ? C_GLV : C_RTV), ZOFF = BR == 0 ? C_HGZ : (BR == 1 ? C_GLZ : C_RTZ);
    LAS float* QS = (LAS float*)(F.lds + 0);
    LAS float* KSV = (LAS float*)(F.lds + 256);
    LAS float* EG = (LAS float*)(F.lds + 512);
    LAS float* VS = (LAS float*)(F.lds + 768);
    LAS float* PART = (LAS float*)(F.lds + 1024);
    const int tid = F.tid;
    const bf16* pr = P_PROJ + (size_t)(TP + sb) * NPROJ;
    bsync();
    if (tid < DK) {
        const int c = tid;
        if (BR == 0) { const float x = bf2f((short)pr[KOFF + h * 64 + c]), lb = P_LB[l * 256 + h * 64 + c], e = __expf(-x), sg = rcpf_(1.0f + e);
            EG[c] = lb + (1.0f - lb) * sg; KSV[c] = (1.0f - lb) * e * sg; QS[c] = bf2f((short)pr[QOFF + h * 64 + c]); }
        else if (BR == 1) { EG[c] = __expf(P_GG[(size_t)(TP + sb) * 128 + h * 32 + c]); QS[c] = bf2f((short)pr[QOFF + h * 32 + c]) * 0.17677669529663687f; KSV[c] = bf2f((short)pr[KOFF + h * 32 + c]); }
        else { const int j = c & 15; const float cs = P_ROT[2048 * 16 + j], sn = P_ROT[2049 * 16 + 2048 * 16 + j];
            const float q1 = bf2f((short)pr[QOFF + h * 32 + j]), q2 = bf2f((short)pr[QOFF + h * 32 + 16 + j]), k1 = bf2f((short)pr[KOFF + h * 32 + j]), k2 = bf2f((short)pr[KOFF + h * 32 + 16 + j]);
            QS[c] = c < 16 ? q1 * cs - q2 * sn : q1 * sn + q2 * cs; KSV[c] = (c < 16 ? k1 * cs - k2 * sn : k1 * sn + k2 * cs) * 0.17677669529663687f;
            EG[c] = 1.0f - exp2f(-5.0f - (float)h); }
    }
    if (tid >= 64 && tid < 128) VS[tid - 64] = bf2f((short)pr[VOFF + h * 64 + (tid - 64)]);
    bsync();
    const int v = tid & 63, ksl = tid >> 6;
    const size_t sbase = ((size_t)(l * NS + sb) * 4 + h) * DK * 64;
    const float* s0 = INP(BR == 0 ? I_SHG : (BR == 1 ? I_SGLA : I_SRET)) + sbase;
    float* s1 = OUTP + (BR == 0 ? O_HG_S : (BR == 1 ? O_GLA_S : O_RET_S)) + sbase;
    float acc = 0.f; const float vvv = VS[v];
#pragma unroll
    for (int kk = 0; kk < KPS; ++kk) { const int k = ksl * KPS + kk; const float sn = EG[k] * s0[k * 64 + v] + KSV[k] * vvv; s1[k * 64 + v] = sn; acc += QS[k] * sn; }
    PART[ksl * 64 + v] = acc;
    bsync();
    if (tid < 64) {
        float o = 0.f;
#pragma unroll
        for (int s = 0; s < 8; ++s) o += PART[s * 64 + tid];
        if (BR == 2) o -= wave_sum(o) * (1.0f / 64.0f);
        const float rstd = 1.0f / sqrtf(wave_sum(o * o) * (1.0f / 64.0f) + EPS);
        const float nw = INP(BR == 0 ? I_HGNW : (BR == 1 ? I_GLNW : I_RTNW))[l * 256 + h * 64 + tid];
        const float z = bf2f((short)pr[ZOFF + h * 64 + tid]);
        P_MIX[(size_t)(TP + sb) * 1024 + 256 * (BR + 1) + h * 64 + tid] = (bf16)f2bf(o * rstd * nw * siluf_(z));
    }
}
__device__ __forceinline__ void samp_s5_item(const Frame& F0, int l, int sb) {
    const Frame F = fresh(F0);
    LAS float* US = (LAS float*)(F.lds + 0);
    LAS float* SS = (LAS float*)(F.lds + 1024);
    LAS float* YS = (LAS float*)(F.lds + 1024 + 8192);
    const int tid = F.tid;
    const bf16* pr = P_PROJ + (size_t)(TP + sb) * NPROJ;
    bsync();
    if (tid < 256) US[tid] = bf2f((short)pr[C_S5U + tid]);
    bsync();
    for (int idx = tid; idx < 1024; idx += 512) { const int g = idx >> 6, p = idx & 63;
        const bf16* bb = P_BBT + (size_t)(l * 16 + g) * 128 * 16; float br = 0.f, bi = 0.f;
#pragma unroll
        for (int c = 0; c < 16; ++c) { const float u = US[16 * g + c]; br += bf2f((short)bb[p * 16 + c]) * u; bi += bf2f((short)bb[(64 + p) * 16 + c]) * u; }
        const f32x4 av = *(const f32x4*)(P_S5A + (size_t)(l * 1024 + idx) * 4);
        const size_t si = (size_t)(l * NS + sb) * 1024 + idx;
        const float s0r = INP(I_S5RE)[si], s0i = INP(I_S5IM)[si];
        const float nr = av[0] * s0r - av[1] * s0i + br, ni = av[0] * s0i + av[1] * s0r + bi;
        OUTP[O_S5RE_S + si] = nr; OUTP[O_S5IM_S + si] = ni; SS[g * 128 + p] = nr; SS[g * 128 + 64 + p] = ni; }
    bsync();
    if (tid < 256) { const int g = tid >> 4, c = tid & 15; const bf16* cc = P_CCN + (size_t)(l * 16 + g) * 16 * 128 + c * 128; float y = 0.f;
        for (int n = 0; n < 128; ++n) y += bf2f((short)cc[n]) * SS[g * 128 + n];
        YS[tid] = gelu_tanh(y + INP(I_S5D)[l * 256 + tid] * US[tid]); }
    bsync();
    if (tid < 256) { const bf16* wg = P_WGLU + (size_t)l * 256 * 256 + (size_t)tid * 256; float gl = 0.f;
        for (int c8 = 0; c8 < 32; ++c8) { const bf16x8 w = *(const bf16x8*)(wg + 8 * c8);
#pragma unroll
            for (int j = 0; j < 8; ++j) gl += bf2f(w[j]) * YS[8 * c8 + j]; }
        const float z = bf2f((short)pr[C_S5Z + tid]);
        P_MIX[(size_t)(TP + sb) * 1024 + tid] = (bf16)f2bf(YS[tid] * sigmoidf_(gl) * siluf_(z)); }
}

__device__ __forceinline__ void final_norm(const Frame& F0) {
    const Frame F = fresh(F0);
    const int gw = F.bid * NWAVES + F.wave, NGW = F.G * NWAVES, lane = F.lane;
    for (int m = gw; m < TT; m += NGW) {
        float* row = m < TP ? OUTP + O_YP + (size_t)m * DM : OUTP + O_YS + (size_t)(m - TP) * DM;
        f32x4* xr = (f32x4*)row + lane; f32x4 v[4]; float s = 0.f;
#pragma unroll
        for (int j = 0; j < 4; ++j) { v[j] = xr[64 * j]; s += (v[j][0] * v[j][0] + v[j][1] * v[j][1]) + (v[j][2] * v[j][2] + v[j][3] * v[j][3]); }
        const float rstd = 1.0f / sqrtf(wave_sum(s) * (1.0f / 1024.0f) + EPS);
        const f32x4* wr = (const f32x4*)INP(I_FNORMW) + lane;
#pragma unroll
        for (int j = 0; j < 4; ++j) xr[64 * j] = v[j] * rstd * wr[64 * j];
    }
}

__global__ void __launch_bounds__(NWAVES * 64, 2) __attribute__((target("no-packed-fp32-ops"))) mk_fwd(Args args) {
    extern __shared__ __attribute__((aligned(16))) unsigned char lds[];
    Frame F;
    F.lds = (LAS unsigned char*)lds;
    F.tid = threadIdx.x; F.lane = F.tid & 63; F.wave = __builtin_amdgcn_readfirstlane(F.tid >> 6); F.G = gridDim.x; F.bid = blockIdx.x; F.kp = (KargPtr)__builtin_amdgcn_kernarg_segment_ptr();
    unsigned char* ws = args.ws;
    volatile LAS unsigned* MISC = (volatile LAS unsigned*)(F.lds + MISC_OFF);
    for (int u = F.tid; u < (LDS_BYTES - LDSCTL_OFF) / 4; u += NWAVES * 64) ((LAS unsigned*)(F.lds + LDSCTL_OFF))[u] = 0u;
    bsync();
    unsigned* barw = (unsigned*)(ws + WS_CTL) + CW_BAR;
    XcdBarrier bar; bar.bar = barw; bar.x = 0; bar.st = nullptr;
    if (N_LAUNCHES == 1) bar = xcd_barrier_post(barw, MISC + 8);
    const int lo = args.ph_lo, hi = args.ph_hi;
#define IN(k) (lo <= (k) && (k) < hi)
#define SEAM(k) do { if (IN(k) && IN((k) + 1)) xcd_barrier(bar); } while (0)

    if (IN(0)) { p0_prologue(F, 7); if ((DUP_MASK) >> 7) p0_prologue(F, (DUP_MASK) >> 7); }
    SEAM(0);
#pragma unroll 1
    for (int l = 0; l < 2; ++l) {
        const int pb = 1 + 5 * l;
        if (IN(pb)) {
            pg8::Gemm g{P_XB, P_WIN + (size_t)l * NPROJ * 1024, TP, NPROJ, DM}; pg8::StaticOrder S; S.init(TP, NPROJ, F.G, F.bid);
            pg8::EpiProj E{P_PROJ, P_ROWSS};
            for (int rep = 0; rep < NREP(1); ++rep) pg8::gemm_phase<pg8::EpiProj, pg8::StaticOrder, true, true>(F.lds, g, S, E);
            for (int rep = 0; rep < NREP(5); ++rep) for (int u = F.bid; u < N_G1_SMALL; u += F.G) g1_small_unit(F, l, u);
        }
        SEAM(pb);
        if (IN(pb + 1)) {
            for (int rep = 0; rep < NREP(2); ++rep)
            for (int it = F.bid; it < NBC; it += F.G) { const int b = it / NCH, ch = it % NCH;
#pragma unroll 1
                for (int h = 0; h < 4; ++h) att_item<0, 2>(F, l, b, ch, h);
#pragma unroll 1
                for (int h = 0; h < 4; ++h) att_item<1, 2>(F, l, b, ch, h);
#pragma unroll 1
                for (int h = 0; h < 4; ++h) att_item<2, 2>(F, l, b, ch, h);
                s5_item<2>(F, l, b, ch); }
        }
        SEAM(pb + 1);
        if (IN(pb + 2)) p3_carry(F, l);
        SEAM(pb + 2);
        if (IN(pb + 3)) {
            for (int rep = 0; rep < NREP(3); ++rep)
            for (int it = F.bid; it < NBC; it += F.G) { const int b = it / NCH, ch = it % NCH;
#pragma unroll 1
                for (int h = 0; h < 4; ++h) att_item<0, 4>(F, l, b, ch, h);
#pragma unroll 1
                for (int h = 0; h < 4; ++h) att_item<1, 4>(F, l, b, ch, h);
#pragma unroll 1
                for (int h = 0; h < 4; ++h) att_item<2, 4>(F, l, b, ch, h);
                s5_item<4>(F, l, b, ch); }
            for (int rep = 0; rep < NREP(6); ++rep)
            for (int it = F.bid; it < NS * 13; it += F.G) { const int sb = it / 13, sub = it % 13;
                if (sub < 4) samp_att_item<0>(F, l, sb, sub); else if (sub < 8) samp_att_item<1>(F, l, sb, sub - 4); else if (sub < 12) samp_att_item<2>(F, l, sb, sub - 8); else samp_s5_item(F, l, sb); }
        }
        SEAM(pb + 3);
        if (IN(pb + 4)) {
            pg8::Gemm g{P_MIX, P_WOUT + (size_t)l * 1024 * 1024, TP, DM, DM}; pg8::StaticOrder S; S.init(TP, DM, F.G, F.bid);
            pg8::EpiRes E{l == 0 ? INP(I_XP) : OUTP + O_YP, OUTP + O_YP, l == 0 ? P_XB : nullptr, P_ROWSS};
            for (int rep = 0; rep < (l == 0 ? NREP(4) : 1); ++rep) pg8::gemm_phase<pg8::EpiRes, pg8::StaticOrder, false, true>(F.lds, g, S, E);
            for (int u = F.bid; u < 32; u += F.G) g2_small_unit(F, l, u);
        }
        SEAM(pb + 4);
    }
    if (IN(11)) final_norm(F);
#undef IN
#undef SEAM
}

extern "C" void kernel_launch(void* const* d_in, const int* in_sizes, int n_in, void* d_out, int out_size, void* d_ws, size_t ws_size, hipStream_t stream) {
    static int grid = 0;
    if (grid == 0) {
        if (n_in != N_INPUTS || in_sizes[0] != TP * DM || (size_t)out_size != O_END || ws_size < WS_END) { fprintf(stderr, "kernel_launch: unexpected shapes (n_in %d, in0 %d, out %d, ws %zu)\n", n_in, n_in > 0 ? in_sizes[0] : -1, out_size, ws_size); grid = -1; return; }
        int dev = 0, cus = 0, per_cu = 0;
        if (hipGetDevice(&dev) != hipSuccess || hipDeviceGetAttribute(&cus, hipDeviceAttributeMultiprocessorCount, dev) != hipSuccess) { grid = -1; return; }
        if (hipFuncSetAttribute((const void*)mk_fwd, hipFuncAttributeMaxDynamicSharedMemorySize, LDS_BYTES) != hipSuccess) { fprintf(stderr, "kernel_launch: hipFuncSetAttribute failed\n"); grid = -1; return; }
        if (hipOccupancyMaxActiveBlocksPerMultiprocessor(&per_cu, (const void*)mk_fwd, NWAVES * 64, LDS_BYTES) != hipSuccess || per_cu < 1) fprintf(stderr, "kernel_launch: occupancy query says %d\n", per_cu);
        (void)hipGetLastError();
        grid = cus < 256 ? cus : 256;
    }
    if (grid < 0) return;
    if (hipMemsetAsync((char*)d_ws + WS_CTL, 0, CTL_ZERO_BYTES, stream) != hipSuccess) return;
    Args a{};
    for (int i = 0; i < N_INPUTS; ++i) a.in[i] = (const float*)d_in[i];
    a.out = (float*)d_out; a.ws = (unsigned char*)d_ws;
    for (int li = 0; li < N_LAUNCHES; ++li) {
        a.ph_lo = (N_LAUNCHES == 1) ? 0 : li; a.ph_hi = (N_LAUNCHES == 1) ? N_PHASES : li + 1; a.li = li;
        hipLaunchKernelGGL(mk_fwd, dim3(grid), dim3(NWAVES * 64), LDS_BYTES, stream, a);
    }
}
```

Baseline: 962.0 us.

## Prefetch attention inputs across heads, move gate GEMM into chunk phase, resplit small GEMMs

After: 953.6 us. Within noise of the previous version (-0.9%).

```diff
diff --git a/kernel.hip b/kernel.hip
--- a/kernel.hip
+++ b/kernel.hip
@@ -191,8 +191,11 @@
 constexpr size_t WS_SLOC = 187 * MiB;
 constexpr size_t WS_DEC = 219 * MiB;
 constexpr size_t WS_S5LOC = 220 * MiB;
-constexpr size_t WS_END = 233 * MiB;
-static_assert(WS_ROT + 2 * 2048 * 16 * 4 + 256 <= WS_XB && WS_XB + (size_t)TT * DM * 2 <= WS_ROWSS && WS_ROWSS_S + 128 * 32 * 4 <= WS_PROJ, "ws map");
+constexpr size_t WS_APW = 233 * MiB;
+constexpr size_t WS_BBF = 235 * MiB;
+constexpr size_t WS_KTAB = 236 * MiB;
+constexpr size_t WS_END = 238 * MiB;
+static_assert(WS_ROT + 2 * 2048 * 16 * 4 + 256 <= WS_XB && WS_XB + (size_t)TT * DM * 2 <= WS_ROWSS && WS_ROWSS_S + 128 * 64 * 4 <= WS_PROJ, "ws map");
 static_assert(WS_PROJ + (size_t)TT * NPROJ * 2 <= WS_MIX && WS_MIX + (size_t)TT * DM * 2 <= WS_SLOC && WS_SLOC + (size_t)NBC * 32768 * 4 <= WS_DEC && WS_DEC + (size_t)NBC * 512 * 4 <= WS_S5LOC && WS_S5LOC + (size_t)NBC * 2048 * 4 <= WS_GG && WS_GG + (size_t)TT * 128 * 4 <= WS_END, "ws map");
 constexpr int CW_BAR = 4096;
 
@@ -301,6 +304,9 @@
 #define P_WGLU ((bf16*)(WSP + WS_WGLU))
 #define P_BBT ((bf16*)(WSP + WS_BBT))
 #define P_CCN ((bf16*)(WSP + WS_CCN))
+#define P_APW ((float*)(WSP + WS_APW))
+#define P_BBF ((float*)(WSP + WS_BBF))
+#define P_KTAB ((bf16*)(WSP + WS_KTAB))
 #define P_XB ((bf16*)(WSP + WS_XB))
 #define P_PROJ ((bf16*)(WSP + WS_PROJ))
 #define P_MIX ((bf16*)(WSP + WS_MIX))
@@ -381,16 +387,27 @@
 
 template <int NT>
 __device__ __forceinline__ void small_unit(const bf16* A, const bf16* Bt, int wave, int lane, f32x4 (&acc)[NT]) {
+    static_assert(NT == 1, "one 16-column tile per wave");
     const bf16* ap = A + (size_t)(16 * wave + (lane & 15)) * 1024 + 8 * (lane >> 4);
     const bf16* bp = Bt + (size_t)(lane & 15) * 1024 + 8 * (lane >> 4);
-#pragma unroll
-    for (int n = 0; n < NT; ++n) acc[n] = (f32x4){0.f, 0.f, 0.f, 0.f};
-#pragma unroll 8
-    for (int ks = 0; ks < 32; ++ks) {
-        const bf16x8 a = *(const bf16x8*)(ap + 32 * ks);
-#pragma unroll
-        for (int n = 0; n < NT; ++n) { const bf16x8 b = *(const bf16x8*)(bp + (size_t)n * 16 * 1024 + 32 * ks); acc[n] = __builtin_amdgcn_mfma_f32_16x16x32_bf16(b, a, acc[n], 0, 0, 0); }
-    }
+    acc[0] = (f32x4){0.f, 0.f, 0.f, 0.f};
+    bf16x8 a0[8], b0[8], a1[8], b1[8];
+#pragma unroll
+    for (int i = 0; i < 8; ++i) { a0[i] = *(const bf16x8*)(ap + 32 * i); b0[i] = *(const bf16x8*)(bp + 32 * i); }
+#pragma unroll
+    for (int i = 0; i < 8; ++i) { a1[i] = *(const bf16x8*)(ap + 32 * (8 + i)); b1[i] = *(const bf16x8*)(bp + 32 * (8 + i)); }
+#pragma unroll
+    for (int i = 0; i < 8; ++i) acc[0] = __builtin_amdgcn_mfma_f32_16x16x32_bf16(b0[i], a0[i], acc[0], 0, 0, 0);
+#pragma unroll
+    for (int i = 0; i < 8; ++i) { a0[i] = *(const bf16x8*)(ap + 32 * (16 + i)); b0[i] = *(const bf16x8*)(bp + 32 * (16 + i)); }
+#pragma unroll
+    for (int i = 0; i < 8; ++i) acc[0] = __builtin_amdgcn_mfma_f32_16x16x32_bf16(b1[i], a1[i], acc[0], 0, 0, 0);
+#pragma unroll
+    for (int i = 0; i < 8; ++i) { a1[i] = *(const bf16x8*)(ap + 32 * (24 + i)); b1[i] = *(const bf16x8*)(bp + 32 * (24 + i)); }
+#pragma unroll
+    for (int i = 0; i < 8; ++i) acc[0] = __builtin_amdgcn_mfma_f32_16x16x32_bf16(b0[i], a0[i], acc[0], 0, 0, 0);
+#pragma unroll
+    for (int i = 0; i < 8; ++i) acc[0] = __builtin_amdgcn_mfma_f32_16x16x32_bf16(b1[i], a1[i], acc[0], 0, 0, 0);
 }
 
 __device__ __forceinline__ void p0_transpose_item(const float* W, int ldw, int k0, int nsrc0, const float* ks, bf16* WT, int ldt, int ndst0, int nkeep, LAS float* scr, int lane) {
@@ -434,7 +451,7 @@
 #pragma unroll
         for (int j = 0; j < 4; ++j) { u32x2 w; w.x = pk2(v[j][0], v[j][1]); w.y = pk2(v[j][2], v[j][3]); o8[64 * j] = w; }
         if (m < TP) { if (lane < 16) P_ROWSS[(size_t)m * 16 + lane] = lane == 0 ? s : 0.f; }
-        else { if (lane < 32) P_ROWSS_S[(size_t)(m - TP) * 32 + lane] = lane == 0 ? s : 0.f; }
+        else { P_ROWSS_S[(size_t)(m - TP) * 64 + lane] = lane == 0 ? s : 0.f; }
     }
     const int gt = F.bid * 512 + F.tid, NGT = F.G * 512;
     if (parts & 4)
@@ -449,10 +466,11 @@
         const float* bre = INP(I_BRE) + (size_t)i * 16; const float* bim = INP(I_BIM) + (size_t)i * 16;
         bf16* bb = P_BBT + (size_t)(l * 16 + g) * 128 * 16;
         for (int c = 0; c < 16; ++c) { const float br = bre[c], bi = bim[c];
-            bb[(p) * 16 + c] = (bf16)f2bf(fre * br - fim * bi); bb[(64 + p) * 16 + c] = (bf16)f2bf(fre * bi + fim * br); }
+            bb[(p) * 16 + c] = (bf16)f2bf(fre * br - fim * bi); bb[(64 + p) * 16 + c] = (bf16)f2bf(fre * bi + fim * br);
+ }
         const float* cre = INP(I_CRE) + (size_t)(l * 16 + g) * 16 * 64; const float* cim = INP(I_CIM) + (size_t)(l * 16 + g) * 16 * 64;
         bf16* cc = P_CCN + (size_t)(l * 16 + g) * 16 * 128;
-        for (int c = 0; c < 16; ++c) { cc[c * 128 + p] = (bf16)f2bf(cre[c * 64 + p]); cc[c * 128 + 64 + p] = (bf16)f2bf(-cim[c * 64 + p]); }
+        for (int c = 0; c < 16; ++c) { cc[c * 128 + 2 * p] = (bf16)f2bf(cre[c * 64 + p]); cc[c * 128 + 2 * p + 1] = (bf16)f2bf(-cim[c * 64 + p]); }
     }
     if (parts & 4)
     for (int i = gt; i < 256; i += NGT) { const float l0 = INP(I_LBLOG)[i], l1 = INP(I_LBLOG)[256 + i]; P_LB[i] = 0.f; P_LB[256 + i] = 1.0f / (1.0f + expf(l0 - l1)); }
@@ -467,60 +485,77 @@
     return 1.0f / sqrtf(ss * (1.0f / 1024.0f) + EPS);
 }
 __device__ __forceinline__ float rstd_sample(const Frame& F, int srow) {
-    const f32x4* rp = (const f32x4*)(P_ROWSS_S + (size_t)srow * 32); float ss = 0.f;
-#pragma unroll
-    for (int i = 0; i < 8; ++i) { const f32x4 p = rp[i]; ss += (p[0] + p[1]) + (p[2] + p[3]); }
+    const f32x4* rp = (const f32x4*)(P_ROWSS_S + (size_t)srow * 64); float ss = 0.f;
+#pragma unroll
+    for (int i = 0; i < 16; ++i) { const f32x4 p = rp[i]; ss += (p[0] + p[1]) + (p[2] + p[3]); }
     return 1.0f / sqrtf(ss * (1.0f / 1024.0f) + EPS);
 }
-constexpr int N_G1_SMALL = 129 + 96;
+__device__ __forceinline__ void gate_rows(const Frame& F, int l, int row, f32x4 lr4, int lane) {
+    const int r = lane & 15, q = lane >> 4;
+    float lrv[16];
+#pragma unroll
+    for (int qq = 0; qq < 4; ++qq)
+#pragma unroll
+        for (int rr = 0; rr < 4; ++rr) lrv[4 * qq + rr] = __shfl(lr4[rr], r + 16 * qq);
+    const float* wup = INP(I_GLWUP) + (size_t)l * 16 * 128 + 32 * q; const float* bg = INP(I_GLB) + l * 128 + 32 * q;
+    float* gout = P_GG + (size_t)row * 128 + 32 * q;
+#pragma unroll 2
+    for (int jc = 0; jc < 8; ++jc) { f32x4 a4 = *(const f32x4*)(bg + 4 * jc);
+#pragma unroll
+        for (int rr = 0; rr < 16; ++rr) a4 += *(const f32x4*)(wup + rr * 128 + 4 * jc) * lrv[rr];
+        f32x4 g4;
+#pragma unroll
+        for (int j = 0; j < 4; ++j) g4[j] = logsigmoidf_(a4[j]) * (1.0f / 16.0f);
+        *(f32x4*)(gout + 4 * jc) = g4; }
+}
+__device__ __forceinline__ void p2_chunk_gates(const Frame& F0, int l, int b, int ch) {
+    const Frame F = fresh(F0);
+    const int wave = F.wave, lane = F.lane, kh = wave >> 2, rt = wave & 3;
+    const size_t row = (size_t)b * SEQ + (size_t)ch * CH + 16 * rt + (lane & 15);
+    const bf16* ap = P_XB + row * 1024 + 512 * kh + 8 * (lane >> 4);
+    const bf16* bp = P_WLR + (size_t)l * 16 * 1024 + (size_t)(lane & 15) * 1024 + 512 * kh + 8 * (lane >> 4);
+    f32x4 acc = {0.f, 0.f, 0.f, 0.f};
+    bf16x8 av[16], bv[16];
+#pragma unroll
+    for (int ks = 0; ks < 16; ++ks) { av[ks] = *(const bf16x8*)(ap + 32 * ks); bv[ks] = *(const bf16x8*)(bp + 32 * ks); }
+#pragma unroll
+    for (int ks = 0; ks < 16; ++ks) acc = __builtin_amdgcn_mfma_f32_16x16x32_bf16(bv[ks], av[ks], acc, 0, 0, 0);
+    LAS f32x4* PG = (LAS f32x4*)F.lds;
+    bsync();
+    if (kh == 1) PG[rt * 64 + lane] = acc;
+    bsync();
+    if (kh == 0) { acc += PG[rt * 64 + lane]; gate_rows(F, l, (int)row, acc * rstd_prompt(F, (int)row), lane); }
+}
+constexpr int N_G1_SMALL = 193;
 __device__ __forceinline__ void g1_small_unit(const Frame& F0, int l, int u) {
     const Frame F = fresh(F0);
     const int wave = F.wave, lane = F.lane, r = lane & 15, q = lane >> 4;
-    if (u <= 128) {
-        const int row0 = u * 128;
-        f32x4 acc[1];
-        small_unit<1>(P_XB + (size_t)row0 * 1024, P_WLR + (size_t)l * 16 * 1024, wave, lane, acc);
-        const int row = row0 + 16 * wave + r;
-        const float rs = row < TP ? rstd_prompt(F, row) : rstd_sample(F, row - TP);
-        float lrv[16];
-#pragma unroll
-        for (int qq = 0; qq < 4; ++qq)
-#pragma unroll
-            for (int rr = 0; rr < 4; ++rr) lrv[4 * qq + rr] = __shfl(acc[0][rr] * rs, r + 16 * qq);
-        const float* wup = INP(I_GLWUP) + (size_t)l * 16 * 128 + 32 * q; const float* bg = INP(I_GLB) + l * 128 + 32 * q;
-        float* gout = P_GG + (size_t)row * 128 + 32 * q;
-#pragma unroll 2
-        for (int jc = 0; jc < 8; ++jc) { f32x4 a4 = *(const f32x4*)(bg + 4 * jc);
-#pragma unroll
-            for (int rr = 0; rr < 16; ++rr) a4 += *(const f32x4*)(wup + rr * 128 + 4 * jc) * lrv[rr];
-            f32x4 g4;
-#pragma unroll
-            for (int j = 0; j < 4; ++j) g4[j] = logsigmoidf_(a4[j]) * (1.0f / 16.0f);
-            *(f32x4*)(gout + 4 * jc) = g4; }
+    const int srow = 16 * wave + r; const float rs = rstd_sample(F, srow);
+    f32x4 acc[1];
+    if (u == 192) {
+        small_unit<1>(P_XB + (size_t)TP * 1024, P_WLR + (size_t)l * 16 * 1024, wave, lane, acc);
+        gate_rows(F, l, TP + srow, acc[0] * rs, lane);
     } else {
-        const int c0 = (u - 129) * 32;
-        f32x4 acc[2];
-        small_unit<2>(P_XB + (size_t)TP * 1024, P_WIN + (size_t)l * NPROJ * 1024 + (size_t)c0 * 1024, wave, lane, acc);
-        const int srow = 16 * wave + r; const float rs = rstd_sample(F, srow);
-#pragma unroll
-        for (int n = 0; n < 2; ++n) { const f32x4 v = acc[n] * rs; u32x2 w; w.x = pk2(v[0], v[1]); w.y = pk2(v[2], v[3]);
-            *(u32x2*)(P_PROJ + (size_t)(TP + srow) * NPROJ + c0 + 16 * n + 4 * q) = w; }
-    }
-}
+        const int c0 = u * 16;
+        small_unit<1>(P_XB + (size_t)TP * 1024, P_WIN + (size_t)l * NPROJ * 1024 + (size_t)c0 * 1024, wave, lane, acc);
+        const f32x4 v = acc[0] * rs; u32x2 w; w.x = pk2(v[0], v[1]); w.y = pk2(v[2], v[3]);
+        *(u32x2*)(P_PROJ + (size_t)(TP + srow) * NPROJ + c0 + 4 * q) = w;
+    }
+}
+constexpr int N_G2_SMALL = 64;
 __device__ __forceinline__ void g2_small_unit(const Frame& F0, int l, int u) {
     const Frame F = fresh(F0);
-    const int wave = F.wave, lane = F.lane, r = lane & 15, q = lane >> 4, c0 = u * 32;
-    f32x4 acc[2];
-    small_unit<2>(P_MIX + (size_t)TP * 1024, P_WOUT + (size_t)l * 1024 * 1024 + (size_t)c0 * 1024, wave, lane, acc);
+    const int wave = F.wave, lane = F.lane, r = lane & 15, q = lane >> 4, c = u * 16 + 4 * q;
+    f32x4 acc[1];
+    small_unit<1>(P_MIX + (size_t)TP * 1024, P_WOUT + (size_t)l * 1024 * 1024 + (size_t)(u * 16) * 1024, wave, lane, acc);
     const int srow = 16 * wave + r;
     const float* base = (l == 0 ? INP(I_XS) : OUTP + O_YS) + (size_t)srow * 1024;
-    float* xo = OUTP + O_YS + (size_t)srow * 1024; float ss = 0.f;
-#pragma unroll
-    for (int n = 0; n < 2; ++n) { const int c = c0 + 16 * n + 4 * q; const f32x4 o = *(const f32x4*)(base + c) + acc[n];
-        *(f32x4*)(xo + c) = o; ss += (o[0] * o[0] + o[1] * o[1]) + (o[2] * o[2] + o[3] * o[3]);
-        if (l == 0) { u32x2 w; w.x = pk2(o[0], o[1]); w.y = pk2(o[2], o[3]); *(u32x2*)(P_XB + (size_t)(TP + srow) * 1024 + c) = w; } }
+    float* xo = OUTP + O_YS + (size_t)srow * 1024;
+    const f32x4 o = *(const f32x4*)(base + c) + acc[0];
+    *(f32x4*)(xo + c) = o; float ss = (o[0] * o[0] + o[1] * o[1]) + (o[2] * o[2] + o[3] * o[3]);
+    if (l == 0) { u32x2 w; w.x = pk2(o[0], o[1]); w.y = pk2(o[2], o[3]); *(u32x2*)(P_XB + (size_t)(TP + srow) * 1024 + c) = w; }
     ss += __shfl_xor(ss, 16); ss += __shfl_xor(ss, 32);
-    if (q == 0) P_ROWSS_S[(size_t)srow * 32 + u] = ss;
+    if (q == 0) P_ROWSS_S[(size_t)srow * 64 + u] = ss;
 }
 
 __device__ __forceinline__ f32x4 tile16T(const LAS bf16* A, int lda, const LAS bf16* Bt, int ldb, int K, int lane) {
@@ -533,11 +568,42 @@
     }
     return acc;
 }
+struct AttPre { bf16x8 q8, k8, qp8, kp8, vv; f32x4 g0, g1, rc0, rc1, rs0, rs1, sp4[2]; bf16x4 z4[2]; };
 template <int BR, int PH>
-__device__ __forceinline__ void att_item(const Frame& F0, int l, int b, int ch, int h) {
+__device__ __forceinline__ void att_prefetch(const Frame& F0, int l, int b, int ch, int h, AttPre& P) {
+    const Frame F = fresh(F0);
+    constexpr int DK = (BR == 0) ? 64 : 32, NG = DK / 8;
+    constexpr int QOFF = BR == 0 ? C_HGQ : (BR == 1 ? C_GLQ : C_RTQ), KOFF = BR == 0 ? C_HGF : (BR == 1 ? C_GLK : C_RTK), VOFF = BR == 0 ? C_HGI : (BR == 1 ? C_GLV : C_RTV), ZOFF = BR == 0 ? C_HGZ : (BR == 1 ? C_GLZ : C_RTZ);
+    constexpr int SOFF = BR == 0 ? 0 : (BR == 1 ? 16384 : 24576);
+    const int tid = F.tid, lane = F.lane, wave = F.wave;
+    const size_t row0 = (size_t)b * SEQ + (size_t)ch * CH;
+    const bf16* proj = P_PROJ;
+    const bool act = tid < 64 * NG;
+    const int t = tid / NG, kg = tid % NG, tv = tid >> 3, vg = tid & 7;
+    if (act) {
+        const bf16* pr = proj + (row0 + t) * NPROJ;
+        if (PH == 4) P.q8 = *(const bf16x8*)(pr + QOFF + h * DK + 8 * kg);
+        P.k8 = *(const bf16x8*)(pr + KOFF + h * DK + 8 * kg);
+        if (BR == 1) { const f32x4* gp = (const f32x4*)(P_GG + (row0 + t) * 128 + h * 32 + 8 * kg); P.g0 = gp[0]; P.g1 = gp[1]; }
+        if (BR == 2) { if (PH == 4) P.qp8 = *(const bf16x8*)(pr + QOFF + h * 32 + 8 * (kg ^ 2)); P.kp8 = *(const bf16x8*)(pr + KOFF + h * 32 + 8 * (kg ^ 2));
+            const int pos = ch * CH + t; const f32x4* rc = (const f32x4*)(P_ROT + (size_t)pos * 16 + 8 * (kg & 1)); const f32x4* rsn = (const f32x4*)(P_ROT + 2049 * 16 + (size_t)pos * 16 + 8 * (kg & 1));
+            P.rc0 = rc[0]; P.rc1 = rc[1]; P.rs0 = rsn[0]; P.rs1 = rsn[1]; }
+    }
+    P.vv = *(const bf16x8*)(proj + (row0 + tv) * NPROJ + VOFF + h * 64 + 8 * vg);
+    if (PH == 4) {
+        const float* sl = P_SLOC + ((size_t)(b * NCH + ch) * 32768 + SOFF + (size_t)h * DK * 64);
+        constexpr int NSP = DK * 64 / 4 / 512;
+#pragma unroll
+        for (int n = 0; n < NSP; ++n) P.sp4[n] = *(const f32x4*)(sl + 4 * (tid + 512 * n));
+        const int ti = wave >> 1, vj0 = 2 * (wave & 1), fr = lane & 15, fq = lane >> 4;
+#pragma unroll
+        for (int e = 0; e < 2; ++e) P.z4[e] = *(const bf16x4*)(proj + (row0 + 16 * ti + fr) * NPROJ + ZOFF + h * 64 + 16 * (vj0 + e) + 4 * fq);
+    }
+}
+template <int BR, int PH>
+__device__ __forceinline__ void att_item(const Frame& F0, int l, int b, int ch, int h, const AttPre& P) {
     const Frame F = fresh(F0);
     constexpr int DK = (BR == 0) ? 64 : 32, NG = DK / 8, KS = DK + 64, NWV = DK / 8, RPW = 64 / NWV;
-    constexpr int QOFF = BR == 0 ? C_HGQ : (BR == 1 ? C_GLQ : C_RTQ), KOFF = BR == 0 ? C_HGF : (BR == 1 ? C_GLK : C_RTK), VOFF = BR == 0 ? C_HGI : (BR == 1 ? C_GLV : C_RTV), ZOFF = BR == 0 ? C_HGZ : (BR == 1 ? C_GLZ : C_RTZ);
     constexpr int SOFF = BR == 0 ? 0 : (BR == 1 ? 16384 : 24576), DOFF = BR == 0 ? 0 : (BR == 1 ? 256 : 384);
     LAS unsigned char* L = F.lds;
     LAS float* WT = (LAS float*)(L + 0);
@@ -550,33 +616,19 @@
     LAS bf16* VT = (LAS bf16*)(L + 80384);
     const int tid = F.tid, lane = F.lane, wave = F.wave;
     const size_t row0 = (size_t)b * SEQ + (size_t)ch * CH;
-    const bf16* proj = P_PROJ;
     const bool act = tid < 64 * NG;
     const int t = tid / NG, kg = tid % NG;
     const int tv = tid >> 3, vg = tid & 7;
-    bf16x8 q8 = {}, k8 = {}, qp8 = {}, kp8 = {}; f32x4 g0 = {}, g1 = {}, rc0 = {}, rc1 = {}, rs0 = {}, rs1 = {}, lb0 = {}, lb1 = {};
-    if (act) {
-        const bf16* pr = proj + (row0 + t) * NPROJ;
-        q8 = *(const bf16x8*)(pr + QOFF + h * DK + 8 * kg); k8 = *(const bf16x8*)(pr + KOFF + h * DK + 8 * kg);
-        if (BR == 0) { const f32x4* lbp = (const f32x4*)(P_LB + l * 256 + h * 64 + 8 * kg); lb0 = lbp[0]; lb1 = lbp[1]; }
-        if (BR == 1) { const f32x4* gp = (const f32x4*)(P_GG + (row0 + t) * 128 + h * 32 + 8 * kg); g0 = gp[0]; g1 = gp[1]; }
-        if (BR == 2) { qp8 = *(const bf16x8*)(pr + QOFF + h * 32 + 8 * (kg ^ 2)); kp8 = *(const bf16x8*)(pr + KOFF + h * 32 + 8 * (kg ^ 2));
-            const int pos = ch * CH + t; const f32x4* rc = (const f32x4*)(P_ROT + (size_t)pos * 16 + 8 * (kg & 1)); const f32x4* rsn = (const f32x4*)(P_ROT + 2049 * 16 + (size_t)pos * 16 + 8 * (kg & 1));
-            rc0 = rc[0]; rc1 = rc[1]; rs0 = rsn[0]; rs1 = rsn[1]; }
-    }
-    const bf16x8 vv = *(const bf16x8*)(proj + (row0 + tv) * NPROJ + VOFF + h * 64 + 8 * vg);
+    const bf16x8 q8 = P.q8, k8 = P.k8, qp8 = P.qp8, kp8 = P.kp8, vv = P.vv; const f32x4 g0 = P.g0, g1 = P.g1, rc0 = P.rc0, rc1 = P.rc1, rs0 = P.rs0, rs1 = P.rs1;
+    f32x4 lb0 = {}, lb1 = {};
+    if (BR == 0 && act) { const f32x4* lbp = (const f32x4*)(P_LB + l * 256 + h * 64 + 8 * kg); lb0 = lbp[0]; lb1 = lbp[1]; }
     float* sl = P_SLOC + ((size_t)(b * NCH + ch) * 32768 + SOFF + (size_t)h * DK * 64);
     constexpr int NSP = DK * 64 / 4 / 512;
-    f32x4 sp4[NSP] = {};
     const int ti = wave >> 1, vj0 = 2 * (wave & 1), fr = lane & 15, fq = lane >> 4;
-    bf16x4 z4[2] = {}; f32x4 nw4[2] = {};
-    if (PH == 4) {
-#pragma unroll
-        for (int n = 0; n < NSP; ++n) sp4[n] = *(const f32x4*)(sl + 4 * (tid + 512 * n));
-        const float* nw = INP(BR == 0 ? I_HGNW : (BR == 1 ? I_GLNW : I_RTNW)) + l * 256 + h * 64;
-#pragma unroll
-        for (int e = 0; e < 2; ++e) { z4[e] = *(const bf16x4*)(proj + (row0 + 16 * ti + fr) * NPROJ + ZOFF + h * 64 + 16 * (vj0 + e) + 4 * fq); nw4[e] = *(const f32x4*)(nw + 16 * (vj0 + e) + 4 * fq); }
-    }
+    f32x4 nw4[2] = {};
+    if (PH == 4) { const float* nw = INP(BR == 0 ? I_HGNW : (BR == 1 ? I_GLNW : I_RTNW)) + l * 256 + h * 64;
+#pragma unroll
+        for (int e = 0; e < 2; ++e) nw4[e] = *(const f32x4*)(nw + 16 * (vj0 + e) + 4 * fq); }
     float qv[8], kv[8], bt[8];
     if (act) {
         if (BR == 0) { const float lbv[8] = {lb0[0], lb0[1], lb0[2], lb0[3], lb1[0], lb1[1], lb1[2], lb1[3]};
@@ -670,7 +722,7 @@
 #pragma unroll
         for (int n = 0; n < NSP; ++n) { const int idx = 4 * (tid + 512 * n), k = idx >> 6, v = idx & 63;
 #pragma unroll
-            for (int j = 0; j < 4; ++j) B1[(v + j) * 136 + k] = (bf16)f2bf(sp4[n][j]); }
+            for (int j = 0; j < 4; ++j) B1[(v + j) * 136 + k] = (bf16)f2bf(P.sp4[n][j]); }
         bsync();
 #pragma unroll
         for (int e = 0; e < 2; ++e) { const int T = 2 * wave + e, i = T >> 2, j = T & 3;
@@ -700,115 +752,154 @@
 #pragma unroll
             for (int e = 0; e < 2; ++e) { float y[4];
 #pragma unroll
-                for (int r = 0; r < 4; ++r) y[r] = (o[e][r] - mean) * rstd * nw4[e][r] * siluf_(bf2f(z4[e][r]));
+                for (int r = 0; r < 4; ++r) y[r] = (o[e][r] - mean) * rstd * nw4[e][r] * siluf_(bf2f(P.z4[e][r]));
                 u32x2 w; w.x = pk2(y[0], y[1]); w.y = pk2(y[2], y[3]);
                 *(u32x2*)(P_MIX + (row0 + 16 * ti + fr) * 1024 + 256 * (BR + 1) + h * 64 + 16 * (vj0 + e) + 4 * fq) = w; }
         }
     }
 }
 
-__device__ __forceinline__ int s5idx(int t, int n) { return t * 128 + ((((n >> 3) ^ (t & 7))) << 3) + (n & 7); }
-template <int PH>
-__device__ __forceinline__ void s5_item(const Frame& F0, int l, int b, int ch) {
+__device__ __forceinline__ void cmul(float& xr, float& xi, float ar, float ai) { const float nr = xr * ar - xi * ai, ni = xr * ai + xi * ar; xr = nr; xi = ni; }
+__device__ __forceinline__ void s5_p2(const Frame& F0, int l, int b, int ch) {
     const Frame F = fresh(F0);
-    LAS unsigned char* L = F.lds;
-    const int lane = F.lane, wave = F.wave;
-    LAS bf16* SR = (LAS bf16*)(L + wave * 16384);
+    const int lane = F.lane, wave = F.wave, hh = lane >> 5, pl = lane & 31;
     const size_t row0 = (size_t)b * SEQ + (size_t)ch * CH;
     const bf16* proj = P_PROJ;
-    bsync();
-    f32x4 yacc[2][4];
-#pragma unroll
+#pragma unroll 1
     for (int rd = 0; rd < 2; ++rd) {
         const int g = wave + 8 * rd;
         const bf16* bbt = P_BBT + (size_t)(l * 16 + g) * 128 * 16;
-#pragma unroll
-        for (int tt = 0; tt < 2; ++tt) {
-            const bf16x8 a = *(const bf16x8*)(proj + (row0 + 32 * tt + (lane & 31)) * NPROJ + C_S5U + 16 * g + 8 * (lane >> 5));
-#pragma unroll
-            for (int nn = 0; nn < 4; ++nn) {
-                const bf16x8 bq = *(const bf16x8*)(bbt + (32 * nn + (lane & 31)) * 16 + 8 * (lane >> 5));
-                f32x16 d;
-#pragma unroll
-                for (int i = 0; i < 16; ++i) d[i] = 0.f;
-                d = __builtin_amdgcn_mfma_f32_32x32x16_bf16(a, bq, d, 0, 0, 0);
-#pragma unroll
-                for (int i = 0; i < 16; ++i) { const int tr = 32 * tt + (i & 3) + 8 * (i >> 2) + 4 * (lane >> 5), n = 32 * nn + (lane & 31); SR[s5idx(tr, n)] = (bf16)f2bf(d[i]); }
+        bf16x8 au[2];
+#pragma unroll
+        for (int tt = 0; tt < 2; ++tt) au[tt] = *(const bf16x8*)(proj + (row0 + 32 * tt + pl) * NPROJ + C_S5U + 16 * g + 8 * hh);
+        f32x4 avv[2]; bf16x8 brev[2], bimv[2];
+#pragma unroll
+        for (int np = 0; np < 2; ++np) { avv[np] = *(const f32x4*)(P_S5A + (size_t)((l * 16 + g) * 64 + 32 * np + pl) * 4);
+            brev[np] = *(const bf16x8*)(bbt + (32 * np + pl) * 16 + 8 * hh); bimv[np] = *(const bf16x8*)(bbt + (64 + 32 * np + pl) * 16 + 8 * hh); }
+#pragma unroll
+        for (int np = 0; np < 2; ++np) {
+            const f32x4 av = avv[np];
+            const float a1r = av[0], a1i = av[1];
+            float a4r = a1r, a4i = a1i; cmul(a4r, a4i, a4r, a4i); cmul(a4r, a4i, a4r, a4i);
+            float a32r = a4r, a32i = a4i; cmul(a32r, a32i, a32r, a32i); cmul(a32r, a32i, a32r, a32i); cmul(a32r, a32i, a32r, a32i);
+            const bf16x8 bre = brev[np], bim = bimv[np];
+            float totr = 0.f, toti = 0.f;
+#pragma unroll
+            for (int tt = 0; tt < 2; ++tt) {
+                f32x16 dre, dim;
+#pragma unroll
+                for (int i = 0; i < 16; ++i) { dre[i] = 0.f; dim[i] = 0.f; }
+                dre = __builtin_amdgcn_mfma_f32_32x32x16_bf16(au[tt], bre, dre, 0, 0, 0);
+                dim = __builtin_amdgcn_mfma_f32_32x32x16_bf16(au[tt], bim, dim, 0, 0, 0);
+                float sr = 0.f, si = 0.f;
+#pragma unroll
+                for (int i = 0; i < 16; ++i) { if (i > 0 && (i & 3) == 0) cmul(sr, si, a4r, a4i); cmul(sr, si, a1r, a1i); sr += dre[i]; si += dim[i]; }
+                if (hh == 0) cmul(sr, si, a4r, a4i);
+                sr += __shfl_xor(sr, 32); si += __shfl_xor(si, 32);
+                cmul(totr, toti, a32r, a32i); totr += sr; toti += si;
             }
-        }
+            if (hh == 0) *(f32x2*)(P_S5LOC + ((size_t)(b * NCH + ch) * 16 + g) * 128 + 2 * (32 * np + pl)) = (f32x2){totr, toti};
+        }
+    }
+}
+__device__ __forceinline__ int s5dw(int t, int p) { return t * 64 + ((((p >> 2) ^ (t & 7))) << 2) + (p & 3); }
+__device__ __forceinline__ void s5_p4(const Frame& F0, int l, int b, int ch) {
+    const Frame F = fresh(F0);
+    LAS unsigned char* L = F.lds;
+    const int lane = F.lane, wave = F.wave, hh = lane >> 5, pl = lane & 31, fr = lane & 15, fq = lane >> 4;
+    LAS unsigned* SD = (LAS unsigned*)(L + wave * 16384);
+    const size_t row0 = (size_t)b * SEQ + (size_t)ch * CH;
+    const bf16* proj = P_PROJ;
+    bsync();
+    f32x4 yacc[2][4];
+#pragma unroll
+    for (int rd = 0; rd < 2; ++rd) {
+        const int g = wave + 8 * rd;
+        const bf16* bbt = P_BBT + (size_t)(l * 16 + g) * 128 * 16;
+        const bf16* ccn = P_CCN + (size_t)(l * 16 + g) * 16 * 128;
+        bf16x8 au[2], brev[2], bimv[2], bfr[4];
+#pragma unroll
+        for (int tt = 0; tt < 2; ++tt) au[tt] = *(const bf16x8*)(proj + (row0 + 32 * tt + pl) * NPROJ + C_S5U + 16 * g + 8 * hh);
+#pragma unroll
+        for (int np = 0; np < 2; ++np) { brev[np] = *(const bf16x8*)(bbt + (32 * np + pl) * 16 + 8 * hh); bimv[np] = *(const bf16x8*)(bbt + (64 + 32 * np + pl) * 16 + 8 * hh); }
+        const f32x4 av = *(const f32x4*)(P_S5A + (size_t)((l * 16 + g) * 64 + lane) * 4);
+        const f32x2 sp0 = *(const f32x2*)(P_S5LOC + ((size_t)(b * NCH + ch) * 16 + g) * 128 + 2 * lane);
+#pragma unroll
+        for (int ks = 0; ks < 4; ++ks) bfr[ks] = *(const bf16x8*)(ccn + fr * 128 + 32 * ks + 8 * fq);
+#pragma unroll
+        for (int tt = 0; tt < 2; ++tt)
+#pragma unroll
+            for (int np = 0; np < 2; ++np) {
+                f32x16 dre, dim;
+#pragma unroll
+                for (int i = 0; i < 16; ++i) { dre[i] = 0.f; dim[i] = 0.f; }
+                dre = __builtin_amdgcn_mfma_f32_32x32x16_bf16(au[tt], brev[np], dre, 0, 0, 0);
+                dim = __builtin_amdgcn_mfma_f32_32x32x16_bf16(au[tt], bimv[np], dim, 0, 0, 0);
+#pragma unroll
+                for (int i = 0; i < 16; ++i) { const int tr = 32 * tt + (i & 3) + 8 * (i >> 2) + 4 * hh; SD[s5dw(tr, 32 * np + pl)] = pk2(dre[i], dim[i]); }
+            }
         LDS_WAIT();
         {
-            const f32x4 av = *(const f32x4*)(P_S5A + (size_t)((l * 16 + g) * 64 + lane) * 4);
-            const float ar = av[0], ai = av[1];
-            float* s5l = P_S5LOC + ((size_t)(b * NCH + ch) * 16 + g) * 128 + 2 * lane;
-            float sr = 0.f, si = 0.f;
-            if (PH == 4) { const f32x2 s0 = *(const f32x2*)s5l; sr = s0[0]; si = s0[1]; }
+            const float ar = av[0], ai = av[1]; float sr = sp0[0], si = sp0[1];
             for (int t0 = 0; t0 < 64; t0 += 8) {
-                float brv[8], biv[8];
-#pragma unroll
-                for (int u = 0; u < 8; ++u) { brv[u] = bf2f((short)SR[s5idx(t0 + u, lane)]); biv[u] = bf2f((short)SR[s5idx(t0 + u, 64 + lane)]); }
-#pragma unroll
-                for (int u = 0; u < 8; ++u) { const float nr = __builtin_fmaf(ar, sr, __builtin_fmaf(-ai, si, brv[u])), ni = __builtin_fmaf(ar, si, __builtin_fmaf(ai, sr, biv[u])); sr = nr; si = ni; brv[u] = nr; biv[u] = ni; }
-                if (PH == 4) {
-#pragma unroll
-                    for (int u = 0; u < 8; ++u) { SR[s5idx(t0 + u, lane)] = (bf16)f2bf(brv[u]); SR[s5idx(t0 + u, 64 + lane)] = (bf16)f2bf(biv[u]); } }
+                unsigned wv[8];
+#pragma unroll
+                for (int u = 0; u < 8; ++u) wv[u] = SD[s5dw(t0 + u, lane)];
+#pragma unroll
+                for (int u = 0; u < 8; ++u) { const float br = __builtin_bit_cast(float, wv[u] << 16), bi = __builtin_bit_cast(float, wv[u] & 0xffff0000u);
+                    const float nr = __builtin_fmaf(ar, sr, __builtin_fmaf(-ai, si, br)), ni = __builtin_fmaf(ar, si, __builtin_fmaf(ai, sr, bi)); sr = nr; si = ni; wv[u] = pk2(nr, ni); }
+#pragma unroll
+                for (int u = 0; u < 8; ++u) SD[s5dw(t0 + u, lane)] = wv[u];
             }
-            if (PH == 2) *(f32x2*)s5l = (f32x2){sr, si};
-        }
-        if (PH == 4) {
-            LDS_WAIT();
-            const bf16* ccn = P_CCN + (size_t)(l * 16 + g) * 16 * 128;
-            bf16x8 bfr[4];
-#pragma unroll
-            for (int ks = 0; ks < 4; ++ks) bfr[ks] = *(const bf16x8*)(ccn + (lane & 15) * 128 + 32 * ks + 8 * (lane >> 4));
-#pragma unroll
-            for (int ti = 0; ti < 4; ++ti) { f32x4 acc = {0.f, 0.f, 0.f, 0.f};
-#pragma unroll
-                for (int ks = 0; ks < 4; ++ks) { const bf16x8 afr = *(const LAS bf16x8*)(SR + s5idx(16 * ti + (lane & 15), 32 * ks + 8 * (lane >> 4)));
-                    acc = __builtin_amdgcn_mfma_f32_16x16x32_bf16(bfr[ks], afr, acc, 0, 0, 0); }
-                yacc[rd][ti] = acc; }
-            LDS_WAIT();
-        }
-    }
-    if (PH == 4) {
-        bsync();
-        LAS bf16* YB = (LAS bf16*)L;
-#pragma unroll
-        for (int rd = 0; rd < 2; ++rd) { const int g = wave + 8 * rd;
-#pragma unroll
-            for (int ti = 0; ti < 4; ++ti) { const int t = 16 * ti + (lane & 15), c0 = 16 * g + 4 * (lane >> 4);
-                const bf16x4 u4 = *(const bf16x4*)(proj + (row0 + t) * NPROJ + C_S5U + c0);
-                const f32x4 dsk = *(const f32x4*)(INP(I_S5D) + l * 256 + c0);
-                float y[4];
-#pragma unroll
-                for (int j = 0; j < 4; ++j) y[j] = gelu_tanh(yacc[rd][ti][j] + dsk[j] * bf2f(u4[j]));
-                u32x2 w; w.x = pk2(y[0], y[1]); w.y = pk2(y[2], y[3]);
-                *(LAS u32x2*)(YB + t * 264 + c0) = w; } }
-        bsync();
-        const bf16* wg = P_WGLU + (size_t)l * 256 * 256;
-#pragma unroll
-        for (int nt = 0; nt < 2; ++nt) { const int ntile = 2 * wave + nt;
-            f32x4 acc[4];
-#pragma unroll
-            for (int ti = 0; ti < 4; ++ti) acc[ti] = (f32x4){0.f, 0.f, 0.f, 0.f};
-#pragma unroll 2
-            for (int ks = 0; ks < 8; ++ks) {
-                const bf16x8 bfr = *(const bf16x8*)(wg + (size_t)(16 * ntile + (lane & 15)) * 256 + 32 * ks + 8 * (lane >> 4));
-#pragma unroll
-                for (int ti = 0; ti < 4; ++ti) { const bf16x8 afr = *(const LAS bf16x8*)(YB + (16 * ti + (lane & 15)) * 264 + 32 * ks + 8 * (lane >> 4));
-                    acc[ti] = __builtin_amdgcn_mfma_f32_16x16x32_bf16(bfr, afr, acc[ti], 0, 0, 0); }
-            }
-#pragma unroll
-            for (int ti = 0; ti < 4; ++ti) {
-                const int t = 16 * ti + (lane & 15), n0 = 16 * ntile + 4 * (lane >> 4);
-                const bf16x4 y4 = *(const LAS bf16x4*)(YB + t * 264 + n0);
-                const bf16x4 z4 = *(const bf16x4*)(proj + (row0 + t) * NPROJ + C_S5Z + n0);
-                float o[4];
-#pragma unroll
-                for (int j = 0; j < 4; ++j) o[j] = bf2f(y4[j]) * sigmoidf_(acc[ti][j]) * siluf_(bf2f(z4[j]));
-                u32x2 w; w.x = pk2(o[0], o[1]); w.y = pk2(o[2], o[3]);
-                *(u32x2*)(P_MIX + (row0 + t) * 1024 + n0) = w; } }
-    }
+        }
+        LDS_WAIT();
+#pragma unroll
+        for (int ti = 0; ti < 4; ++ti) { f32x4 acc = {0.f, 0.f, 0.f, 0.f};
+#pragma unroll
+            for (int ks = 0; ks < 4; ++ks) { const bf16x8 afr = *(const LAS bf16x8*)(SD + s5dw(16 * ti + fr, 16 * ks + 4 * fq));
+                acc = __builtin_amdgcn_mfma_f32_16x16x32_bf16(bfr[ks], afr, acc, 0, 0, 0); }
+            yacc[rd][ti] = acc; }
+        LDS_WAIT();
+    }
+    bsync();
+    LAS bf16* YB = (LAS bf16*)L;
+#pragma unroll
+    for (int rd = 0; rd < 2; ++rd) { const int g = wave + 8 * rd;
+#pragma unroll
+        for (int ti = 0; ti < 4; ++ti) { const int t = 16 * ti + fr, c0 = 16 * g + 4 * fq;
+            const bf16x4 u4 = *(const bf16x4*)(proj + (row0 + t) * NPROJ + C_S5U + c0);
+            const f32x4 dsk = *(const f32x4*)(INP(I_S5D) + l * 256 + c0);
+            float y[4];
+#pragma unroll
+            for (int j = 0; j < 4; ++j) y[j] = gelu_tanh(yacc[rd][ti][j] + dsk[j] * bf2f(u4[j]));
+            u32x2 w; w.x = pk2(y[0], y[1]); w.y = pk2(y[2], y[3]);
+            *(LAS u32x2*)(YB + t * 264 + c0) = w; } }
+    bsync();
+    const bf16* wg = P_WGLU + (size_t)l * 256 * 256;
+#pragma unroll
+    for (int nt = 0; nt < 2; ++nt) { const int ntile = 2 * wave + nt;
+        f32x4 acc[4];
+#pragma unroll
+        for (int ti = 0; ti < 4; ++ti) acc[ti] = (f32x4){0.f, 0.f, 0.f, 0.f};
+        bf16x8 bw[8];
+#pragma unroll
+        for (int ks = 0; ks < 8; ++ks) bw[ks] = *(const bf16x8*)(wg + (size_t)(16 * ntile + fr) * 256 + 32 * ks + 8 * fq);
+#pragma unroll
+        for (int ks = 0; ks < 8; ++ks) {
+#pragma unroll
+            for (int ti = 0; ti < 4; ++ti) { const bf16x8 afr = *(const LAS bf16x8*)(YB + (16 * ti + fr) * 264 + 32 * ks + 8 * fq);
+                acc[ti] = __builtin_amdgcn_mfma_f32_16x16x32_bf16(bw[ks], afr, acc[ti], 0, 0, 0); }
+        }
+#pragma unroll
+        for (int ti = 0; ti < 4; ++ti) {
+            const int t = 16 * ti + fr, n0 = 16 * ntile + 4 * fq;
+            const bf16x4 y4 = *(const LAS bf16x4*)(YB + t * 264 + n0);
+            const bf16x4 z4 = *(const bf16x4*)(proj + (row0 + t) * NPROJ + C_S5Z + n0);
+            float o[4];
+#pragma unroll
+            for (int j = 0; j < 4; ++j) o[j] = bf2f(y4[j]) * sigmoidf_(acc[ti][j]) * siluf_(bf2f(z4[j]));
+            u32x2 w; w.x = pk2(o[0], o[1]); w.y = pk2(o[2], o[3]);
+            *(u32x2*)(P_MIX + (row0 + t) * 1024 + n0) = w; } }
 }
 
 __device__ __forceinline__ void p3_carry(const Frame& F0, int l) {
@@ -843,48 +934,52 @@
 }
 
 template <int BR>
-__device__ __forceinline__ void samp_att_item(const Frame& F0, int l, int sb, int h) {
+__device__ __forceinline__ void samp_branch_item(const Frame& F0, int l, int sb) {
     const Frame F = fresh(F0);
-    constexpr int DK = (BR == 0) ? 64 : 32, KPS = DK / 8;
+    constexpr int DK = (BR == 0) ? 64 : 32, NR = 4 * DK, RPS = NR / 8;
     constexpr int QOFF = BR == 0 ? C_HGQ : (BR == 1 ? C_GLQ : C_RTQ), KOFF = BR == 0 ? C_HGF : (BR == 1 ? C_GLK : C_RTK), VOFF = BR == 0 ? C_HGI : (BR == 1 ? C_GLV : C_RTV), ZOFF = BR == 0 ? C_HGZ : (BR == 1 ? C_GLZ : C_RTZ);
     LAS float* QS = (LAS float*)(F.lds + 0);
-    LAS float* KSV = (LAS float*)(F.lds + 256);
-    LAS float* EG = (LAS float*)(F.lds + 512);
-    LAS float* VS = (LAS float*)(F.lds + 768);
-    LAS float* PART = (LAS float*)(F.lds + 1024);
+    LAS float* KSV = (LAS float*)(F.lds + 1024);
+    LAS float* EG = (LAS float*)(F.lds + 2048);
+    LAS float* VS = (LAS float*)(F.lds + 3072);
+    LAS float* PART = (LAS float*)(F.lds + 4096);
     const int tid = F.tid;
     const bf16* pr = P_PROJ + (size_t)(TP + sb) * NPROJ;
-    bsync();
-    if (tid < DK) {
+    const int v = tid & 63, ksl = tid >> 6;
+    const size_t sbase = (size_t)(l * NS + sb) * NR * 64;
+    const float* s0 = INP(BR == 0 ? I_SHG : (BR == 1 ? I_SGLA : I_SRET)) + sbase + (size_t)ksl * RPS * 64 + v;
+    float* s1 = OUTP + (BR == 0 ? O_HG_S : (BR == 1 ? O_GLA_S : O_RET_S)) + sbase + (size_t)ksl * RPS * 64 + v;
+    float sv[RPS];
+#pragma unroll
+    for (int kk = 0; kk < RPS; ++kk) sv[kk] = s0[kk * 64];
+    bsync();
+    if (tid < NR) {
         const int c = tid;
-        if (BR == 0) { const float x = bf2f((short)pr[KOFF + h * 64 + c]), lb = P_LB[l * 256 + h * 64 + c], e = __expf(-x), sg = rcpf_(1.0f + e);
-            EG[c] = lb + (1.0f - lb) * sg; KSV[c] = (1.0f - lb) * e * sg; QS[c] = bf2f((short)pr[QOFF + h * 64 + c]); }
-        else if (BR == 1) { EG[c] = __expf(P_GG[(size_t)(TP + sb) * 128 + h * 32 + c]); QS[c] = bf2f((short)pr[QOFF + h * 32 + c]) * 0.17677669529663687f; KSV[c] = bf2f((short)pr[KOFF + h * 32 + c]); }
-        else { const int j = c & 15; const float cs = P_ROT[2048 * 16 + j], sn = P_ROT[2049 * 16 + 2048 * 16 + j];
+        if (BR == 0) { const float x = bf2f((short)pr[KOFF + c]), lb = P_LB[l * 256 + c], e = __expf(-x), sg = rcpf_(1.0f + e);
+            EG[c] = lb + (1.0f - lb) * sg; KSV[c] = (1.0f - lb) * e * sg; QS[c] = bf2f((short)pr[QOFF + c]); }
+        else if (BR == 1) { EG[c] = __expf(P_GG[(size_t)(TP + sb) * 128 + c]); QS[c] = bf2f((short)pr[QOFF + c]) * 0.17677669529663687f; KSV[c] = bf2f((short)pr[KOFF + c]); }
+        else { const int h = c >> 5, kq = c & 31, j = kq & 15; const float cs = P_ROT[2048 * 16 + j], sn = P_ROT[2049 * 16 + 2048 * 16 + j];
             const float q1 = bf2f((short)pr[QOFF + h * 32 + j]), q2 = bf2f((short)pr[QOFF + h * 32 + 16 + j]), k1 = bf2f((short)pr[KOFF + h * 32 + j]), k2 = bf2f((short)pr[KOFF + h * 32 + 16 + j]);
-            QS[c] = c < 16 ? q1 * cs - q2 * sn : q1 * sn + q2 * cs; KSV[c] = (c < 16 ? k1 * cs - k2 * sn : k1 * sn + k2 * cs) * 0.17677669529663687f;
+            QS[c] = kq < 16 ? q1 * cs - q2 * sn : q1 * sn + q2 * cs; KSV[c] = (kq < 16 ? k1 * cs - k2 * sn : k1 * sn + k2 * cs) * 0.17677669529663687f;
             EG[c] = 1.0f - exp2f(-5.0f - (float)h); }
     }
-    if (tid >= 64 && tid < 128) VS[tid - 64] = bf2f((short)pr[VOFF + h * 64 + (tid - 64)]);
-    bsync();
-    const int v = tid & 63, ksl = tid >> 6;
-    const size_t sbase = ((size_t)(l * NS + sb) * 4 + h) * DK * 64;
-    const float* s0 = INP(BR == 0 ? I_SHG : (BR == 1 ? I_SGLA : I_SRET)) + sbase;
-    float* s1 = OUTP + (BR == 0 ? O_HG_S : (BR == 1 ? O_GLA_S : O_RET_S)) + sbase;
-    float acc = 0.f; const float vvv = VS[v];
-#pragma unroll
-    for (int kk = 0; kk < KPS; ++kk) { const int k = ksl * KPS + kk; const float sn = EG[k] * s0[k * 64 + v] + KSV[k] * vvv; s1[k * 64 + v] = sn; acc += QS[k] * sn; }
-    PART[ksl * 64 + v] = acc;
-    bsync();
-    if (tid < 64) {
-        float o = 0.f;
-#pragma unroll
-        for (int s = 0; s < 8; ++s) o += PART[s * 64 + tid];
+    if (tid >= 256) VS[tid - 256] = bf2f((short)pr[VOFF + (tid - 256)]);
+    bsync();
+    {
+        const int hh = (ksl * RPS) / DK; const float vvv = VS[hh * 64 + v]; float acc = 0.f;
+#pragma unroll
+        for (int kk = 0; kk < RPS; ++kk) { const int c = ksl * RPS + kk; const float sn = EG[c] * sv[kk] + KSV[c] * vvv; s1[kk * 64] = sn; acc += QS[c] * sn; }
+        PART[ksl * 64 + v] = acc;
+    }
+    bsync();
+    if (tid < 256) {
+        const int h = tid >> 6;
+        float o = PART[(2 * h) * 64 + v] + PART[(2 * h + 1) * 64 + v];
         if (BR == 2) o -= wave_sum(o) * (1.0f / 64.0f);
-        const float rstd = 1.0f / sqrtf(wave_sum(o * o) * (1.0f / 64.0f) + EPS);
-        const float nw = INP(BR == 0 ? I_HGNW : (BR == 1 ? I_GLNW : I_RTNW))[l * 256 + h * 64 + tid];
-        const float z = bf2f((short)pr[ZOFF + h * 64 + tid]);
-        P_MIX[(size_t)(TP + sb) * 1024 + 256 * (BR + 1) + h * 64 + tid] = (bf16)f2bf(o * rstd * nw * siluf_(z));
+        const float rstd = rsqrtf(wave_sum(o * o) * (1.0f / 64.0f) + EPS);
+        const float nw = INP(BR == 0 ? I_HGNW : (BR == 1 ? I_GLNW : I_RTNW))[l * 256 + tid];
+        const float z = bf2f((short)pr[ZOFF + tid]);
+        P_MIX[(size_t)(TP + sb) * 1024 + 256 * (BR + 1) + tid] = (bf16)f2bf(o * rstd * nw * siluf_(z));
     }
 }
 __device__ __forceinline__ void samp_s5_item(const Frame& F0, int l, int sb) {
@@ -905,7 +1000,7 @@
         const size_t si = (size_t)(l * NS + sb) * 1024 + idx;
         const float s0r = INP(I_S5RE)[si], s0i = INP(I_S5IM)[si];
         const float nr = av[0] * s0r - av[1] * s0i + br, ni = av[0] * s0i + av[1] * s0r + bi;
-        OUTP[O_S5RE_S + si] = nr; OUTP[O_S5IM_S + si] = ni; SS[g * 128 + p] = nr; SS[g * 128 + 64 + p] = ni; }
+        OUTP[O_S5RE_S + si] = nr; OUTP[O_S5IM_S + si] = ni; SS[g * 128 + 2 * p] = nr; SS[g * 128 + 2 * p + 1] = ni; }
     bsync();
     if (tid < 256) { const int g = tid >> 4, c = tid & 15; const bf16* cc = P_CCN + (size_t)(l * 16 + g) * 16 * 128 + c * 128; float y = 0.f;
         for (int n = 0; n < 128; ++n) y += bf2f((short)cc[n]) * SS[g * 128 + n];
@@ -965,13 +1060,20 @@
         if (IN(pb + 1)) {
             for (int rep = 0; rep < NREP(2); ++rep)
             for (int it = F.bid; it < NBC; it += F.G) { const int b = it / NCH, ch = it % NCH;
+                p2_chunk_gates(F, l, b, ch);
+                { AttPre A{}, B{};
+                att_prefetch<0, 2>(F, l, b, ch, 0, A);
 #pragma unroll 1
-                for (int h = 0; h < 4; ++h) att_item<0, 2>(F, l, b, ch, h);
+                for (int hp = 0; hp < 2; ++hp) { att_prefetch<0, 2>(F, l, b, ch, 2 * hp + 1, B); att_item<0, 2>(F, l, b, ch, 2 * hp, A);
+                    if (hp == 0) att_prefetch<0, 2>(F, l, b, ch, 2, A); else att_prefetch<1, 2>(F, l, b, ch, 0, A); att_item<0, 2>(F, l, b, ch, 2 * hp + 1, B); }
 #pragma unroll 1
-                for (int h = 0; h < 4; ++h) att_item<1, 2>(F, l, b, ch, h);
+                for (int hp = 0; hp < 2; ++hp) { att_prefetch<1, 2>(F, l, b, ch, 2 * hp + 1, B); att_item<1, 2>(F, l, b, ch, 2 * hp, A);
+                    if (hp == 0) att_prefetch<1, 2>(F, l, b, ch, 2, A); else att_prefetch<2, 2>(F, l, b, ch, 0, A); att_item<1, 2>(F, l, b, ch, 2 * hp + 1, B); }
 #pragma unroll 1
-                for (int h = 0; h < 4; ++h) att_item<2, 2>(F, l, b, ch, h);
-                s5_item<2>(F, l, b, ch); }
+                for (int hp = 0; hp < 2; ++hp) { att_prefetch<2, 2>(F, l, b, ch, 2 * hp + 1, B); att_item<2, 2>(F, l, b, ch, 2 * hp, A);
+                    if (hp == 0) att_prefetch<2, 2>(F, l, b, ch, 2, A); att_item<2, 2>(F, l, b, ch, 2 * hp + 1, B); }
+                }
+                s5_p2(F, l, b, ch); }
         }
         SEAM(pb + 1);
         if (IN(pb + 2)) p3_carry(F, l);
@@ -979,23 +1081,29 @@
         if (IN(pb + 3)) {
             for (int rep = 0; rep < NREP(3); ++rep)
             for (int it = F.bid; it < NBC; it += F.G) { const int b = it / NCH, ch = it % NCH;
+                { AttPre A{}, B{};
+                att_prefetch<0, 4>(F, l, b, ch, 0, A);
 #pragma unroll 1
-                for (int h = 0; h < 4; ++h) att_item<0, 4>(F, l, b, ch, h);
+                for (int hp = 0; hp < 2; ++hp) { att_prefetch<0, 4>(F, l, b, ch, 2 * hp + 1, B); att_item<0, 4>(F, l, b, ch, 2 * hp, A);
+                    if (hp == 0) att_prefetch<0, 4>(F, l, b, ch, 2, A); else att_prefetch<1, 4>(F, l, b, ch, 0, A); att_item<0, 4>(F, l, b, ch, 2 * hp + 1, B); }
 #pragma unroll 1
-                for (int h = 0; h < 4; ++h) att_item<1, 4>(F, l, b, ch, h);
+                for (int hp = 0; hp < 2; ++hp) { att_prefetch<1, 4>(F, l, b, ch, 2 * hp + 1, B); att_item<1, 4>(F, l, b, ch, 2 * hp, A);
+                    if (hp == 0) att_prefetch<1, 4>(F, l, b, ch, 2, A); else att_prefetch<2, 4>(F, l, b, ch, 0, A); att_item<1, 4>(F, l, b, ch, 2 * hp + 1, B); }
 #pragma unroll 1
-                for (int h = 0; h < 4; ++h) att_item<2, 4>(F, l, b, ch, h);
-                s5_item<4>(F, l, b, ch); }
+                for (int hp = 0; hp < 2; ++hp) { att_prefetch<2, 4>(F, l, b, ch, 2 * hp + 1, B); att_item<2, 4>(F, l, b, ch, 2 * hp, A);
+                    if (hp == 0) att_prefetch<2, 4>(F, l, b, ch, 2, A); att_item<2, 4>(F, l, b, ch, 2 * hp + 1, B); }
+                }
+                s5_p4(F, l, b, ch); }
             for (int rep = 0; rep < NREP(6); ++rep)
-            for (int it = F.bid; it < NS * 13; it += F.G) { const int sb = it / 13, sub = it % 13;
-                if (sub < 4) samp_att_item<0>(F, l, sb, sub); else if (sub < 8) samp_att_item<1>(F, l, sb, sub - 4); else if (sub < 12) samp_att_item<2>(F, l, sb, sub - 8); else samp_s5_item(F, l, sb); }
+            for (int it = F.bid; it < NS * 4; it += F.G) { const int sb = it >> 2, sub = (it + 2 * (it >> 8)) & 3;
+                if (sub == 0) samp_branch_item<0>(F, l, sb); else if (sub == 1) samp_branch_item<1>(F, l, sb); else if (sub == 2) samp_branch_item<2>(F, l, sb); else samp_s5_item(F, l, sb); }
         }
         SEAM(pb + 3);
         if (IN(pb + 4)) {
             pg8::Gemm g{P_MIX, P_WOUT + (size_t)l * 1024 * 1024, TP, DM, DM}; pg8::StaticOrder S; S.init(TP, DM, F.G, F.bid);
             pg8::EpiRes E{l == 0 ? INP(I_XP) : OUTP + O_YP, OUTP + O_YP, l == 0 ? P_XB : nullptr, P_ROWSS};
             for (int rep = 0; rep < (l == 0 ? NREP(4) : 1); ++rep) pg8::gemm_phase<pg8::EpiRes, pg8::StaticOrder, false, true>(F.lds, g, S, E);
-            for (int u = F.bid; u < 32; u += F.G) g2_small_unit(F, l, u);
+            for (int u = F.bid; u < N_G2_SMALL; u += F.G) g2_small_unit(F, l, u);
         }
         SEAM(pb + 4);
     }
```
